# Kernel tuning notes

Hardware: AMD Instinct MI355X
Metric: run time of the kernel (lower is better)

## Reference

```python
"""Hybrid diffusion / flow-matching backbone: one inference step serving two request groups with the same weights.

Each trunk layer (DEPTH layers, identical structure, separate weights per layer) is a single mixer sub-layer:
  shift, scale, gate = split(SiLU(cond) @ ada_w + ada_b)        cond = c (latent) or c_ctx (context)
  h = RMSNorm(x) * (1 + scale) + shift
  z = h @ in_w  -> columns [hyena v,x1,x2 | NA q,k,v | S5 u | SiLU gate paths (MIX)]
  y = concat(Hyena order-2 long conv, 2-D neighbourhood attention, bidirectional S5 + GLU) * SiLU(gate paths)
  x = x + gate * (y @ out_w)
followed by one final RMSNorm.
Context tokens read only context tokens; latent tokens read all context tokens (cached K/V,
cached final S5 scan states) plus latent tokens. Hyena treats context and latent as separate sequences.

Inputs:
  x_prompt (BATCH, SEQ, D_MODEL)           context tokens of new requests
  x_sample (DEC_BATCH, DEC_SEQ, D_MODEL)   noisy latent tokens (grid rows = DEC_SEQ // GRID_W)
  cache_k, cache_v (DEC_BATCH, DEPTH, NA_HEADS, PAST_LEN, NA_HEAD_DIM)   context keys / values
  state_s5_re, state_s5_im (DEC_BATCH, DEPTH, 2, S5_GROUPS, S5_STATE)    final context S5 states
      (axis 2: 0 = forward scan, 1 = backward scan)
  c (DEC_BATCH, D_MODEL), c_ctx (D_MODEL,), then the weights.
Returns (y_prompt, y_sample, new_cache_k, new_cache_v, new_state_s5_re, new_state_s5_im):
  y_prompt (BATCH, SEQ, D_MODEL), y_sample (DEC_BATCH, DEC_SEQ, D_MODEL),
  new_cache_k, new_cache_v (BATCH, DEPTH, NA_HEADS, SEQ, NA_HEAD_DIM),
  new_state_s5_re, new_state_s5_im (BATCH, DEPTH, 2, S5_GROUPS, S5_STATE).
"""
import math
import jax, jax.numpy as jnp
from jax import lax
import numpy as np

D_MODEL = 1024
BATCH = 32
SEQ = 256
DEPTH = 2
DEC_BATCH = 2
DEC_SEQ = 4096
PAST_LEN = 256

GRID_W = 64
MIX = D_MODEL
D_HY = D_MODEL // 4
D_NA = D_MODEL // 2
D_S5 = D_MODEL // 4
HYENA_ORDER = 2
HY_SHORT_CONV = 3
HY_BANDS = 16
HY_FEAT = 1 + 2 * HY_BANDS
HY_FILTER_HIDDEN = 64
HY_DECAY_SLOW = math.log(100.0) / 1.5
HY_DECAY_FAST = math.log(100.0) / 0.3
NA_HEAD_DIM = 64
NA_HEADS = D_NA // NA_HEAD_DIM
WIN_R_MAX = 8
WIN_C = 16
Q_COLS = 16
BAND = 32
N_COL_BLOCKS = GRID_W // Q_COLS
ROPE_BASE = 10000.0
ROPE_PAIRS = NA_HEAD_DIM // 4
Q_BLOCK = 128
S5_CH = 16
S5_GROUPS = D_S5 // S5_CH
S5_STATE = 64
S5_DT_MIN = 1e-3
S5_DT_MAX = 1e-1
IN_WIDTH = 3 * D_HY + 3 * D_NA + D_S5 + MIX
EPS = 1e-6
F32 = jnp.float32


def _rms_norm(x, g):
    x32 = x.astype(F32)
    y = x32 * lax.rsqrt(jnp.mean(x32 * x32, axis=-1, keepdims=True) + EPS)
    return (y * g.astype(F32)).astype(x.dtype)


def _pre(x, mod, norm_g, in_w):
    shift, scale, gate = jnp.split(mod, 3, axis=-1)
    h = _rms_norm(x, norm_g) * (1 + scale) + shift
    return h @ in_w, gate


def _split_proj(z):
    o1 = 3 * D_HY
    o2 = o1 + D_NA
    o3 = o2 + D_NA
    o4 = o3 + D_NA
    o5 = o4 + D_S5
    return jnp.split(z, [o1, o2, o3, o4, o5], axis=-1)


def _heads(t):
    b, l, _ = t.shape
    return t.reshape(b, l, NA_HEADS, NA_HEAD_DIM).transpose(0, 2, 1, 3)


def _merge(t):
    b, h, l, d = t.shape
    return t.transpose(0, 2, 1, 3).reshape(b, l, h * d)


def _post(x, y_hy, y_na, y_s5, g, res_gate, out_w):
    y = jnp.concatenate([y_hy, y_na, y_s5], axis=-1) * jax.nn.silu(g)
    return x + res_gate * (y @ out_w)


def _hyena_filter_spectra(L, f_w1, f_b1, f_w2, f_b2, f_freq, f_w3, decay):
    t = jnp.arange(L, dtype=F32) / L
    ang = 2.0 * jnp.pi * t[:, None] * jnp.arange(1, HY_BANDS + 1, dtype=F32)
    feat = jnp.concatenate([t[:, None], jnp.cos(ang), jnp.sin(ang)], axis=-1)
    freq = f_freq.astype(F32)
    h = jnp.sin(freq * (feat @ f_w1.astype(F32) + f_b1.astype(F32)))
    h = jnp.sin(freq * (h @ f_w2.astype(F32) + f_b2.astype(F32)))
    h = (h @ f_w3.astype(F32)) * jnp.exp(-t[:, None] * jnp.abs(decay.astype(F32)))
    h = h.reshape(L, HYENA_ORDER, 2, D_HY)
    h_fwd, h_bwd = h[:, :, 0], h[:, :, 1]
    taps = jnp.concatenate([h_fwd, jnp.zeros((1, HYENA_ORDER, D_HY), F32), h_bwd[:0:-1]], axis=0)
    taps = taps / jnp.sum(jnp.abs(taps), axis=0, keepdims=True)
    return jnp.fft.rfft(taps, axis=0)


def _fft_conv(u, spec):
    L = u.shape[1]
    U = jnp.fft.rfft(u, n=2 * L, axis=1)
    return jnp.fft.irfft(U * spec[None], n=2 * L, axis=1)[:, :L]


def _hyena(zh, lp):
    L = zh.shape[1]
    w = lp['hy_conv_w']
    pad = HY_SHORT_CONV // 2
    zp = jnp.pad(zh, ((0, 0), (pad, pad), (0, 0)))
    zc = lp['hy_conv_b'] + sum(zp[:, j:j + L] * w[j] for j in range(HY_SHORT_CONV))
    v, x1, x2 = jnp.split(zc.astype(F32), 3, axis=-1)
    spec = _hyena_filter_spectra(L, lp['hy_f_w1'], lp['hy_f_b1'], lp['hy_f_w2'], lp['hy_f_b2'],
                                 lp['hy_f_freq'], lp['hy_f_w3'], lp['hy_decay'])
    bias = lp['hy_bias'].astype(F32)
    z = v
    for o, gate in enumerate((x1, x2)):
        z = gate * (_fft_conv(z, spec[:, o]) + bias[o] * z)
    return z.astype(zh.dtype)


def _rotate(x, ang):
    cos = jnp.cos(ang).astype(x.dtype)
    sin = jnp.sin(ang).astype(x.dtype)
    x1, x2 = jnp.split(x, 2, axis=-1)
    return jnp.concatenate([x1 * cos - x2 * sin, x2 * cos + x1 * sin], axis=-1)


def _axial_rope(x):
    T = x.shape[-2]
    t = jnp.arange(T)
    row = (t // GRID_W).astype(F32)
    col = (t % GRID_W).astype(F32)
    inv = ROPE_BASE ** (-jnp.arange(ROPE_PAIRS, dtype=F32) / ROPE_PAIRS)
    xr, xc = jnp.split(x, 2, axis=-1)
    return jnp.concatenate([_rotate(xr, row[:, None] * inv), _rotate(xc, col[:, None] * inv)], axis=-1)


def _dense_attention(q, k, v):
    b, h, L, d = q.shape
    scale = d ** -0.5
    qb = jnp.moveaxis(q.reshape(b, h, L // Q_BLOCK, Q_BLOCK, d), 2, 0)

    def blk(qi):
        s = jnp.einsum('bhqd,bhkd->bhqk', qi, k, preferred_element_type=F32) * scale
        p = jax.nn.softmax(s, axis=-1).astype(v.dtype)
        return jnp.einsum('bhqk,bhkd->bhqd', p, v)

    o = lax.map(blk, qb)
    return jnp.moveaxis(o, 0, 2).reshape(b, h, L, d)


def _band_tables():
    qcol = np.arange(GRID_W).reshape(N_COL_BLOCKS, Q_COLS)
    cstart = np.clip(qcol - WIN_C // 2, 0, GRID_W - WIN_C)
    bstart = np.clip(qcol[:, 0] - WIN_C // 2, 0, GRID_W - BAND)
    bcol = bstart[:, None] + np.arange(BAND)
    off = bcol[:, None, :] - qcol[:, :, None]
    valid = (bcol[:, None, :] >= cstart[:, :, None]) & (bcol[:, None, :] < cstart[:, :, None] + WIN_C)
    col_idx = np.clip(off, -(WIN_C - 1), WIN_C - 1) + (WIN_C - 1)
    return bcol, col_idx, valid


def _na_latent(q_rot, q_raw, k_rot, v, k_ctx, v_ctx, rpb):
    b, h, T, d = q_rot.shape
    R = T // GRID_W
    wr = min(WIN_R_MAX, R)
    scale = d ** -0.5
    bcol, col_idx, valid = _band_tables()
    kg = k_rot.reshape(b, h, R, GRID_W, d)
    vg = v.reshape(b, h, R, GRID_W, d)

    def per_row(a):
        return jnp.moveaxis(a.reshape(b, h, R, N_COL_BLOCKS, Q_COLS, d), 2, 0)

    valid_j = jnp.asarray(valid)[:, :, None, :]
    rpb_cols = rpb.astype(F32)[:, :, col_idx]

    def row_block(args):
        r, qr, qc = args
        rs = jnp.clip(r - wr // 2, 0, R - wr)
        kb = lax.dynamic_slice_in_dim(kg, rs, wr, axis=2)[:, :, :, bcol]
        vb = lax.dynamic_slice_in_dim(vg, rs, wr, axis=2)[:, :, :, bcol]
        s_win = jnp.einsum('bhnqd,bhrnkd->bhnqrk', qr, kb, preferred_element_type=F32) * scale
        row_idx = rs + jnp.arange(wr) - r + (WIN_R_MAX - 1)
        bias = jnp.take(rpb_cols, row_idx, axis=1).transpose(0, 2, 3, 1, 4)
        s_win = jnp.where(valid_j, s_win + bias, -jnp.inf)
        s_win = s_win.reshape(b, h, N_COL_BLOCKS, Q_COLS, wr * BAND)
        s_ctx = jnp.einsum('bhnqd,bhld->bhnql', qc, k_ctx, preferred_element_type=F32) * scale
        p = jax.nn.softmax(jnp.concatenate([s_win, s_ctx], axis=-1), axis=-1).astype(v.dtype)
        p_win = p[..., :wr * BAND].reshape(b, h, N_COL_BLOCKS, Q_COLS, wr, BAND)
        p_ctx = p[..., wr * BAND:]
        o = (jnp.einsum('bhnqrk,bhrnkd->bhnqd', p_win, vb)
             + jnp.einsum('bhnql,bhld->bhnqd', p_ctx, v_ctx))
        return o.reshape(b, h, GRID_W, d)

    out = lax.map(row_block, (jnp.arange(R), per_row(q_rot), per_row(q_raw)))
    return jnp.moveaxis(out, 0, 2).reshape(b, h, T, d)


def _diag_scan(lam_bar, bu, s0):
    a = jnp.broadcast_to(lam_bar, bu.shape)

    def combine(left, right):
        return left[0] * right[0], right[0] * left[1] + right[1]

    a_cum, s = lax.associative_scan(combine, (a, bu), axis=1)
    return s + a_cum * s0[:, None]


def _s5(u, s0_re, s0_im, lp):
    b, L, _ = u.shape
    u32 = u.astype(F32)
    ug = u32.reshape(b, L, S5_GROUPS, S5_CH).astype(jnp.complex64)
    lam = lax.complex(lp['s5_a_re'].astype(F32), lp['s5_a_im'].astype(F32))
    dt = jnp.exp(lp['s5_log_dt'].astype(F32))[..., None]
    lam_bar = jnp.exp(lam * dt)
    b_mat = lax.complex(lp['s5_b_re'].astype(F32), lp['s5_b_im'].astype(F32))
    b_bar = ((lam_bar - 1.0) / lam)[..., None] * b_mat
    c_mat = lax.complex(lp['s5_c_re'].astype(F32), lp['s5_c_im'].astype(F32))
    s0 = lax.complex(s0_re.astype(F32), s0_im.astype(F32))
    bu = jnp.einsum('blgc,egpc->eblgp', ug, b_bar)
    s_f = _diag_scan(lam_bar[0], bu[0], s0[:, 0])
    s_b = _diag_scan(lam_bar[1], bu[1][:, ::-1], s0[:, 1])[:, ::-1]
    y = (jnp.einsum('blgp,gcp->blgc', s_f, c_mat[0])
         + jnp.einsum('blgp,gcp->blgc', s_b, c_mat[1])).real
    y = y.reshape(b, L, D_S5) + lp['s5_d'].astype(F32) * u32
    y = jax.nn.gelu(y)
    y = y * jax.nn.sigmoid(y @ lp['s5_glu_w'].astype(F32) + lp['s5_glu_b'].astype(F32))
    fin = jnp.stack([s_f[:, -1], s_b[:, 0]], axis=1)
    return y.astype(u.dtype), fin.real.astype(u.dtype), fin.imag.astype(u.dtype)


def _context_layer(x, mod, lp):
    b = x.shape[0]
    z, res_gate = _pre(x, mod, lp['norm_g'], lp['in_w'])
    zh, q, k, v, su, g = _split_proj(z)
    y_hy = _hyena(zh, lp)
    qh, kh, vh = _heads(q), _heads(k), _heads(v)
    y_na = _merge(_dense_attention(qh, kh, vh))
    s0 = jnp.zeros((b, 2, S5_GROUPS, S5_STATE), F32)
    y_s5, fin_re, fin_im = _s5(su, s0, s0, lp)
    x = _post(x, y_hy, y_na, y_s5, g, res_gate, lp['out_w'])
    return x, kh, vh, fin_re, fin_im


def _latent_layer(x, mod, k_ctx, v_ctx, s0_re, s0_im, lp):
    z, res_gate = _pre(x, mod, lp['norm_g'], lp['in_w'])
    zh, q, k, v, su, g = _split_proj(z)
    y_hy = _hyena(zh, lp)
    qh, kh, vh = _heads(q), _heads(k), _heads(v)
    y_na = _merge(_na_latent(_axial_rope(qh), qh, _axial_rope(kh), vh, k_ctx, v_ctx, lp['na_rpb']))
    y_s5, _, _ = _s5(su, s0_re, s0_im, lp)
    return _post(x, y_hy, y_na, y_s5, g, res_gate, lp['out_w'])


def setup_inputs(seed: int = 0) -> dict:
    key = jax.random.key(seed)
    ks = jax.random.split(key, 35)

    def nrm(i, shape, s=1.0):
        return jax.random.normal(ks[i], shape, F32) * s

    decay_base = jnp.concatenate(
        [jnp.linspace(HY_DECAY_SLOW, HY_DECAY_FAST, D_HY, dtype=F32)] * (HYENA_ORDER * 2))
    return {
        'x_prompt': nrm(0, (BATCH, SEQ, D_MODEL)),
        'x_sample': nrm(1, (DEC_BATCH, DEC_SEQ, D_MODEL)),
        'cache_k': nrm(2, (DEC_BATCH, DEPTH, NA_HEADS, PAST_LEN, NA_HEAD_DIM)),
        'cache_v': nrm(3, (DEC_BATCH, DEPTH, NA_HEADS, PAST_LEN, NA_HEAD_DIM)),
        'state_s5_re': nrm(4, (DEC_BATCH, DEPTH, 2, S5_GROUPS, S5_STATE), 0.1),
        'state_s5_im': nrm(5, (DEC_BATCH, DEPTH, 2, S5_GROUPS, S5_STATE), 0.1),
        'c': nrm(6, (DEC_BATCH, D_MODEL)),
        'c_ctx': nrm(7, (D_MODEL,)),
        'norm_g': 1.0 + nrm(8, (DEPTH, D_MODEL), 0.02),
        'ada_w': nrm(9, (DEPTH, D_MODEL, 3 * D_MODEL), D_MODEL ** -0.5),
        'ada_b': nrm(10, (DEPTH, 3 * D_MODEL), 0.02),
        'in_w': nrm(11, (DEPTH, D_MODEL, IN_WIDTH), D_MODEL ** -0.5),
        'out_w': nrm(12, (DEPTH, MIX, D_MODEL), MIX ** -0.5),
        'hy_conv_w': nrm(13, (DEPTH, HY_SHORT_CONV, 3 * D_HY), HY_SHORT_CONV ** -0.5),
        'hy_conv_b': nrm(14, (DEPTH, 3 * D_HY), 0.02),
        'hy_f_w1': nrm(15, (DEPTH, HY_FEAT, HY_FILTER_HIDDEN), HY_FEAT ** -0.5),
        'hy_f_b1': nrm(16, (DEPTH, HY_FILTER_HIDDEN), 0.1),
        'hy_f_w2': nrm(17, (DEPTH, HY_FILTER_HIDDEN, HY_FILTER_HIDDEN), HY_FILTER_HIDDEN ** -0.5),
        'hy_f_b2': nrm(18, (DEPTH, HY_FILTER_HIDDEN), 0.1),
        'hy_f_freq': 1.0 + nrm(19, (DEPTH, HY_FILTER_HIDDEN), 0.02),
        'hy_f_w3': nrm(20, (DEPTH, HY_FILTER_HIDDEN, HYENA_ORDER * 2 * D_HY), HY_FILTER_HIDDEN ** -0.5),
        'hy_decay': decay_base[None] + nrm(21, (DEPTH, HYENA_ORDER * 2 * D_HY), 0.05),
        'hy_bias': nrm(22, (DEPTH, HYENA_ORDER, D_HY)),
        'na_rpb': nrm(23, (DEPTH, NA_HEADS, 2 * WIN_R_MAX - 1, 2 * WIN_C - 1), 0.1),
        's5_a_re': -0.5 + nrm(24, (DEPTH, 2, S5_GROUPS, S5_STATE), 0.01),
        's5_a_im': jnp.pi * jnp.arange(S5_STATE, dtype=F32) + nrm(25, (DEPTH, 2, S5_GROUPS, S5_STATE), 0.01),
        's5_log_dt': jax.random.uniform(ks[26], (DEPTH, 2, S5_GROUPS), F32,
                                        minval=math.log(S5_DT_MIN), maxval=math.log(S5_DT_MAX)),
        's5_b_re': nrm(27, (DEPTH, 2, S5_GROUPS, S5_STATE, S5_CH), (2 * S5_CH) ** -0.5),
        's5_b_im': nrm(28, (DEPTH, 2, S5_GROUPS, S5_STATE, S5_CH), (2 * S5_CH) ** -0.5),
        's5_c_re': nrm(29, (DEPTH, 2, S5_GROUPS, S5_CH, S5_STATE), S5_STATE ** -0.5),
        's5_c_im': nrm(30, (DEPTH, 2, S5_GROUPS, S5_CH, S5_STATE), S5_STATE ** -0.5),
        's5_d': nrm(31, (DEPTH, D_S5)),
        's5_glu_w': nrm(32, (DEPTH, D_S5, D_S5), D_S5 ** -0.5),
        's5_glu_b': nrm(33, (DEPTH, D_S5), 0.02),
        'final_norm_g': 1.0 + nrm(34, (D_MODEL,), 0.02),
    }


def reference(x_prompt, x_sample, cache_k, cache_v, state_s5_re, state_s5_im, c, c_ctx,
              norm_g, ada_w, ada_b, in_w, out_w, hy_conv_w, hy_conv_b, hy_f_w1, hy_f_b1,
              hy_f_w2, hy_f_b2, hy_f_freq, hy_f_w3, hy_decay, hy_bias, na_rpb,
              s5_a_re, s5_a_im, s5_log_dt, s5_b_re, s5_b_im, s5_c_re, s5_c_im, s5_d,
              s5_glu_w, s5_glu_b, final_norm_g):
    xp = x_prompt
    xs = x_sample
    new_k, new_v, new_re, new_im = [], [], [], []
    for l in range(DEPTH):
        lp = {
            'norm_g': norm_g[l], 'in_w': in_w[l], 'out_w': out_w[l],
            'hy_conv_w': hy_conv_w[l], 'hy_conv_b': hy_conv_b[l],
            'hy_f_w1': hy_f_w1[l], 'hy_f_b1': hy_f_b1[l], 'hy_f_w2': hy_f_w2[l], 'hy_f_b2': hy_f_b2[l],
            'hy_f_freq': hy_f_freq[l], 'hy_f_w3': hy_f_w3[l], 'hy_decay': hy_decay[l], 'hy_bias': hy_bias[l],
            'na_rpb': na_rpb[l],
            's5_a_re': s5_a_re[l], 's5_a_im': s5_a_im[l], 's5_log_dt': s5_log_dt[l],
            's5_b_re': s5_b_re[l], 's5_b_im': s5_b_im[l], 's5_c_re': s5_c_re[l], 's5_c_im': s5_c_im[l],
            's5_d': s5_d[l], 's5_glu_w': s5_glu_w[l], 's5_glu_b': s5_glu_b[l],
        }
        mod_ctx = (jax.nn.silu(c_ctx) @ ada_w[l] + ada_b[l])[None, None, :]
        xp, kc, vc, fre, fim = _context_layer(xp, mod_ctx, lp)
        new_k.append(kc)
        new_v.append(vc)
        new_re.append(fre)
        new_im.append(fim)
        mod_lat = (jax.nn.silu(c) @ ada_w[l] + ada_b[l])[:, None, :]
        xs = _latent_layer(xs, mod_lat, cache_k[:, l], cache_v[:, l],
                           state_s5_re[:, l], state_s5_im[:, l], lp)
    y_prompt = _rms_norm(xp, final_norm_g)
    y_sample = _rms_norm(xs, final_norm_g)
    new_cache_k = jnp.stack(new_k, axis=1)
    new_cache_v = jnp.stack(new_v, axis=1)
    new_state_s5_re = jnp.stack(new_re, axis=1)
    new_state_s5_im = jnp.stack(new_im, axis=1)
    return (y_prompt, y_sample, new_cache_k, new_cache_v, new_state_s5_re, new_state_s5_im)
```

## Files before the change

### kernel.hip

```cpp
#include <hip/hip_runtime.h>
#include <hip/hip_cooperative_groups.h>
#include <cstdio>
namespace cg = cooperative_groups;

typedef unsigned short u16;
using bf16x8 = __attribute__((ext_vector_type(8))) short;
using f32x4 = __attribute__((ext_vector_type(4))) float;
using f32x16 = __attribute__((ext_vector_type(16))) float;
using u32x4 = __attribute__((ext_vector_type(4))) unsigned;
using u32x2 = __attribute__((ext_vector_type(2))) unsigned;

struct KArgs { const float* in[35]; float* out; char* ws; };
struct Params {
  const unsigned long long* tab;
  __device__ __forceinline__ unsigned long long get(int i) const {
    unsigned long long v = tab[i];
    unsigned lo = __builtin_amdgcn_readfirstlane((unsigned)v), hi = __builtin_amdgcn_readfirstlane((unsigned)(v >> 32));
    return ((unsigned long long)hi << 32) | lo;
  }
  __device__ __forceinline__ const float* in(int i) const { return (const float*)get(i); }
  __device__ __forceinline__ float* out() const { return (float*)get(35); }
  __device__ __forceinline__ char* ws() const { return (char*)get(36); }
};

constexpr size_t OFF_MOD   = 0;
constexpr size_t OFF_WINT  = OFF_MOD   + 73728;
constexpr size_t OFF_WOUTT = OFF_WINT  + 14680064;
constexpr size_t OFF_GLUT  = OFF_WOUTT + 4194304;
constexpr size_t OFF_HBF   = OFF_GLUT  + 262144;
constexpr size_t OFF_Z     = OFF_HBF   + 33554432;
constexpr size_t OFF_QROT  = OFF_Z     + 117440512;
constexpr size_t OFF_VT    = OFF_QROT  + 8388608;
constexpr size_t OFF_TAPS  = OFF_VT    + 16777216;
constexpr size_t TAPS_LAYER = 8388608 + 524288;
constexpr size_t OFF_PSUM  = OFF_TAPS  + 2 * TAPS_LAYER;
constexpr size_t PSUM_LAYER = (128 + 8) * 1024 * 4;
constexpr size_t OFF_CKB   = OFF_PSUM  + 2 * PSUM_LAYER;
constexpr size_t OFF_CVT   = OFF_CKB   + 1048576;
constexpr size_t OFF_ROPE  = OFF_CVT   + 1048576;
constexpr size_t OFF_S5KK  = OFF_ROPE  + 8192;
constexpr size_t OFF_S5E   = OFF_S5KK  + 1048576;
constexpr size_t OFF_S5G   = OFF_S5E   + 8388608;
constexpr size_t OFF_YG    = OFF_S5G   + 8388608;
constexpr size_t OFF_EU    = OFF_YG    + 8388608;
constexpr size_t OFF_SIN   = OFF_EU    + 8388608;
constexpr size_t OFF_BAR   = OFF_SIN   + 4194304;
constexpr size_t OFF_CTR   = OFF_BAR   + 16384;
constexpr size_t WS_TOTAL  = OFF_CTR   + 4096;

constexpr int ZW = 3584;
constexpr size_t OUT_K = 16777216, OUT_V = 25165824, OUT_SRE = 33554432, OUT_SIM = 33685504;
constexpr int LDS_BYTES = 40960;
#ifndef REP_P0
#define REP_P0 1
#endif
#ifndef REP_GIN
#define REP_GIN 1
#endif
#ifndef REP_MIX
#define REP_MIX 1
#endif

__device__ __forceinline__ int opq_v(int x) { asm volatile("" : "+v"(x)); return x; }
__device__ __forceinline__ int opq_s(int x) { asm volatile("" : "+s"(x)); return x; }
__device__ __forceinline__ u16 f2bf(float f) { unsigned u = __float_as_uint(f); u += 0x7fffu + ((u >> 16) & 1u); return (u16)(u >> 16); }
__device__ __forceinline__ float bf2f(u16 h) { return __uint_as_float(((unsigned)h) << 16); }
__device__ __forceinline__ unsigned pack2(float a, float b) { return (unsigned)f2bf(a) | ((unsigned)f2bf(b) << 16); }
__device__ __forceinline__ float silu_f(float x) { return x / (1.f + __expf(-x)); }
__device__ __forceinline__ float warp_sum(float v) { for (int o = 32; o > 0; o >>= 1) v += __shfl_xor(v, o); return v; }
__device__ __forceinline__ f32x16 mfma32(bf16x8 a, bf16x8 b, f32x16 c) { return __builtin_amdgcn_mfma_f32_32x32x16_bf16(a, b, c, 0, 0, 0); }
__device__ __forceinline__ f32x4 mfma16(bf16x8 a, bf16x8 b, f32x4 c) { return __builtin_amdgcn_mfma_f32_16x16x32_bf16(a, b, c, 0, 0, 0); }
__device__ __forceinline__ bf16x8 ld16(const u16* p) { return *reinterpret_cast<const bf16x8*>(p); }
__device__ __forceinline__ bf16x8 zero8() { bf16x8 z = {0, 0, 0, 0, 0, 0, 0, 0}; return z; }
__device__ __forceinline__ float bfl(unsigned w) { return __uint_as_float(w << 16); }
__device__ __forceinline__ float bfh(unsigned w) { return __uint_as_float(w & 0xffff0000u); }

__device__ __forceinline__ const float* xrow(const Params& p, int l, int row) {
  if (l == 0) return row < 8192 ? p.in(0) + (size_t)row * 1024 : p.in(1) + (size_t)(row - 8192) * 1024;
  return p.out() + (size_t)row * 1024;
}
__device__ __forceinline__ int cond_of(int row) { return row < 8192 ? 0 : 1 + ((row - 8192) >> 12); }


#define XB_TMO      128
#define XB_XCNT(j)  (256  + 64 * (j))
#define XB_XSUB(j)  (1280 + 64 * (j))
#define XB_XGEN(j)  (2304 + 64 * (j))
#define XB_TOP      3328
#define XB_TOPGEN   3392
#define XCD_BAR_WORDS 3456
#define XB_SPIN_CAP (1u << 22)
#define LAS __attribute__((address_space(3)))
__device__ __forceinline__ unsigned xb_ld(unsigned* p)              { return __hip_atomic_load(p, __ATOMIC_RELAXED, __HIP_MEMORY_SCOPE_AGENT); }
__device__ __forceinline__ unsigned xb_add(unsigned* p, unsigned v) { return __hip_atomic_fetch_add(p, v, __ATOMIC_RELAXED, __HIP_MEMORY_SCOPE_AGENT); }
__device__ __forceinline__ unsigned xb_xcc_id() { return (unsigned)__builtin_amdgcn_s_getreg((3 << 11) | 20) & 0xFu; }
#define XB_SPIN(cond, bar) do { unsigned _sp = 0; while (cond) { __builtin_amdgcn_s_sleep(1); \
    if ((++_sp & 255u) == 0u) { if (xb_ld(&(bar)[XB_TMO])) break; if (_sp > XB_SPIN_CAP) { atomicAdd(&(bar)[XB_TMO], 1u); break; } } } } while (0)
struct XcdBarrier { unsigned* bar; unsigned x; volatile LAS unsigned* st; };
__device__ __forceinline__ XcdBarrier xcd_barrier_post(unsigned* bar, volatile LAS unsigned* st) {
    XcdBarrier b; b.bar = bar; b.x = xb_xcc_id(); b.st = st;
    if (threadIdx.x == 0) (void)xb_add(&bar[XB_XCNT(b.x)], 1u);
    return b;
}
__device__ __forceinline__ void xcd_barrier_complete(unsigned* bar, unsigned x, unsigned& nloc, unsigned& nx) {
    const unsigned G = gridDim.x * gridDim.y * gridDim.z;
    unsigned sum, cnt, mine, sp = 0u;
    for (;;) {
        sum = 0u; cnt = 0u; mine = 0u;
#pragma unroll
        for (unsigned j = 0; j < 16; ++j) { const unsigned c = xb_ld(&bar[XB_XCNT(j)]); sum += c; cnt += (c > 0u) ? 1u : 0u; mine = (j == x) ? c : mine; }
        if (sum == G) break;
        __builtin_amdgcn_s_sleep(1);
        if ((++sp & 255u) == 0u) { if (xb_ld(&bar[XB_TMO])) break; if (sp > XB_SPIN_CAP) { atomicAdd(&bar[XB_TMO], 1u); break; } }
    }
    nloc = mine > 0u ? mine : 1u; nx = cnt > 0u ? cnt : 1u;
}
__device__ __forceinline__ void xcd_barrier(const XcdBarrier& b) {
    asm volatile("s_waitcnt vmcnt(0)" ::: "memory");
    __syncthreads();
    if (threadIdx.x == 0) {
        unsigned* bar = b.bar;
        __builtin_amdgcn_s_waitcnt(0);
        unsigned nloc = b.st[0], nx = b.st[1];
        if (nloc == 0u) { xcd_barrier_complete(bar, b.x, nloc, nx); b.st[0] = nloc; b.st[1] = nx; }
        const unsigned old = xb_add(&bar[XB_XSUB(b.x)], 1u);
        const unsigned gen = old / nloc;
        if (old + 1u == (gen + 1u) * nloc) {
            __builtin_amdgcn_fence(__ATOMIC_RELEASE, "agent");
            asm volatile("s_waitcnt vmcnt(0)" ::: "memory");
            const unsigned og = xb_add(&bar[XB_TOP], 1u);
            const unsigned tg = og / nx;
            if (og + 1u == (tg + 1u) * nx) xb_add(&bar[XB_TOPGEN], 1u);
            else XB_SPIN(xb_ld(&bar[XB_TOPGEN]) == tg, bar);
            __builtin_amdgcn_fence(__ATOMIC_ACQUIRE, "agent");
            xb_add(&bar[XB_XGEN(b.x)], 1u);
            asm volatile("s_waitcnt vmcnt(0)" ::: "memory");
        } else {
            XB_SPIN(xb_ld(&bar[XB_XGEN(b.x)]) == gen, bar);
            __builtin_amdgcn_fence(__ATOMIC_ACQUIRE, "agent");
            asm volatile("s_waitcnt vmcnt(0)" ::: "memory");
        }
    }
    __syncthreads();
}
__device__ __forceinline__ int next_item(unsigned* ctr, char* smem) {
  volatile int* slot = (volatile int*)(smem + LDS_BYTES + 496);
  __syncthreads();
  if (threadIdx.x == 0) *slot = (int)xb_add(ctr, 1u);
  __syncthreads();
  return *slot;
}

__device__ __forceinline__ void p0_mod(const Params& p, int item, float* lds) {
  const int TIDX = opq_v(threadIdx.x);
  int l = item / 48, n0 = (item % 48) * 64;
  int col = TIDX & 63, ks = TIDX >> 6;
  const float* W = p.in(9) + (size_t)l * 1024 * 3072;
  const float* cc = p.in(6);
  const float* cx = p.in(7);
  float a0 = 0, a1 = 0, a2 = 0;
  for (int k = ks * 256; k < ks * 256 + 256; ++k) {
    float w = W[(size_t)k * 3072 + n0 + col];
    a0 += silu_f(cx[k]) * w; a1 += silu_f(cc[k]) * w; a2 += silu_f(cc[1024 + k]) * w;
  }
  lds[(ks * 3 + 0) * 64 + col] = a0; lds[(ks * 3 + 1) * 64 + col] = a1; lds[(ks * 3 + 2) * 64 + col] = a2;
  __syncthreads();
  if (TIDX < 192) {
    int cnd = TIDX >> 6;
    float s = 0;
    for (int q = 0; q < 4; ++q) s += lds[(q * 3 + cnd) * 64 + col];
    ((float*)(p.ws() + OFF_MOD))[(l * 3 + cnd) * 3072 + n0 + col] = s + p.in(10)[l * 3072 + n0 + col];
  }
  __syncthreads();
}

__device__ __forceinline__ void p0_tr(const float* src, int ldsrc, u16* dst, int lddst, int k0, int n0, float* lds) {
  const int TIDX = opq_v(threadIdx.x);
  for (int e = TIDX; e < 4096; e += 256) { int kk = e >> 6, nn = e & 63; lds[kk * 65 + nn] = src[(size_t)(k0 + kk) * ldsrc + n0 + nn]; }
  __syncthreads();
  for (int e = TIDX; e < 4096; e += 256) { int nn = e >> 6, kk = e & 63; dst[(size_t)(n0 + nn) * lddst + k0 + kk] = f2bf(lds[kk * 65 + nn]); }
  __syncthreads();
}

__device__ __forceinline__ void p0_filter(const Params& p, int l, int lsel, int chunk, float* lds) {
  const int TIDX = opq_v(threadIdx.x);
  const int L = lsel ? 4096 : 256;
  const int t0 = chunk * 32;
  float* feat = lds;
  float* h1 = lds + 1056;
  float* h2 = h1 + 2048;
  const float* w1 = p.in(15) + l * 33 * 64; const float* b1 = p.in(16) + l * 64;
  const float* w2 = p.in(17) + l * 64 * 64; const float* b2 = p.in(18) + l * 64;
  const float* fq = p.in(19) + l * 64;
  const float* w3 = p.in(20) + (size_t)l * 64 * 1024;
  const float* dec = p.in(21) + l * 1024;
  for (int e = TIDX; e < 32 * 33; e += 256) {
    int r = e / 33, f = e % 33; int ti = t0 + r; float v;
    if (f == 0) v = (float)ti / (float)L;
    else {
      int band = f <= 16 ? f : f - 16;
      int rem = (ti * band) % L;
      float ang = 6.283185307179586f * ((float)rem / (float)L);
      v = f <= 16 ? cosf(ang) : sinf(ang);
    }
    feat[e] = v;
  }
  __syncthreads();
  for (int e = TIDX; e < 2048; e += 256) {
    int r = e >> 6, j = e & 63; float s = b1[j];
    for (int f = 0; f < 33; ++f) s += feat[r * 33 + f] * w1[f * 64 + j];
    h1[e] = sinf(fq[j] * s);
  }
  __syncthreads();
  for (int e = TIDX; e < 2048; e += 256) {
    int r = e >> 6, j = e & 63; float s = b2[j];
    for (int k = 0; k < 64; ++k) s += h1[r * 64 + k] * w2[k * 64 + j];
    h2[e] = sinf(fq[j] * s);
  }
  __syncthreads();
  u16* taps = (u16*)(p.ws() + OFF_TAPS + l * TAPS_LAYER + (lsel ? 0 : 8388608));
  float* psum = (float*)(p.ws() + OFF_PSUM + l * PSUM_LAYER) + (lsel ? 0 : 128 * 1024) + chunk * 1024;
  for (int q = 0; q < 4; ++q) {
    int col = q * 256 + TIDX;
    float w[64];
#pragma unroll
    for (int k = 0; k < 64; ++k) w[k] = w3[k * 1024 + col];
    float ad = fabsf(dec[col]);
    bool isb = (col & 256) != 0;
    float asum = 0;
    for (int r8 = 0; r8 < 4; ++r8) {
      unsigned pk[4];
#pragma unroll
      for (int rr = 0; rr < 8; ++rr) {
        int r = r8 * 8 + rr;
        float s = 0;
#pragma unroll
        for (int k = 0; k < 64; ++k) s += h2[r * 64 + k] * w[k];
        int ti = t0 + r;
        s *= __expf(-((float)ti / (float)L) * ad);
        if (!(isb && ti == 0)) asum += fabsf(s);
        u16 hb = f2bf(s);
        if (rr & 1) pk[rr >> 1] |= ((unsigned)hb) << 16; else pk[rr >> 1] = hb;
      }
      u32x4 v = {pk[0], pk[1], pk[2], pk[3]};
      *reinterpret_cast<u32x4*>(taps + (size_t)col * L + t0 + r8 * 8) = v;
    }
    psum[col] = asum;
  }
  __syncthreads();
}

__device__ __forceinline__ void p0_s5(const Params& p, int l, int g, int dir, float* lds) {
  const int TIDX = opq_v(threadIdx.x);
  float2* pw = (float2*)lds;
  float2* bb = pw + 33 * 64;
  float2* cm = bb + 1024;
  const int base = ((l * 2 + dir) * 16 + g);
  const float dt = expf(p.in(26)[base]);
  const int tid = TIDX;
  for (int e = tid; e < 33 * 64; e += 256) {
    int m = e >> 6, pp = e & 63;
    float ar = p.in(24)[base * 64 + pp], ai = p.in(25)[base * 64 + pp];
    float mag = expf(ar * dt * (float)m);
    float ang = ai * dt;
    double angm = (double)ang * (double)m;
    double tw = angm * 0.15915494309189535;
    tw -= floor(tw);
    float a = (float)(tw * 6.283185307179586);
    float sn, cs; sincosf(a, &sn, &cs);
    pw[e] = make_float2(mag * cs, mag * sn);
  }
  for (int e = tid; e < 1024; e += 256) {
    int pp = e >> 4, c = e & 15;
    float ar = p.in(24)[base * 64 + pp], ai = p.in(25)[base * 64 + pp];
    float mag = expf(ar * dt); float sn, cs; sincosf(ai * dt, &sn, &cs);
    float nr = mag * cs - 1.f, ni = mag * sn;
    float den = ar * ar + ai * ai;
    float qr = (nr * ar + ni * ai) / den, qi = (ni * ar - nr * ai) / den;
    float br = p.in(27)[(size_t)base * 1024 + e], bi = p.in(28)[(size_t)base * 1024 + e];
    bb[e] = make_float2(qr * br - qi * bi, qr * bi + qi * br);
    int c2 = e >> 6, p2 = e & 63;
    cm[e] = make_float2(p.in(29)[(size_t)base * 1024 + c2 * 64 + p2], p.in(30)[(size_t)base * 1024 + c2 * 64 + p2]);
  }
  __syncthreads();
  const int lg = l * 16 + g;
  u16* KK = (u16*)(p.ws() + OFF_S5KK) + ((size_t)lg * 2 + dir) * 8192;
  for (int e = tid; e < 8192; e += 256) {
    int m = e >> 8, c = (e >> 4) & 15, c2 = e & 15;
    float s = 0;
    for (int pp = 0; pp < 64; ++pp) {
      float2 C = cm[c * 64 + pp], W = pw[m * 64 + pp], B = bb[pp * 16 + c2];
      float tr = C.x * W.x - C.y * W.y, ti = C.x * W.y + C.y * W.x;
      s += tr * B.x - ti * B.y;
    }
    KK[e] = f2bf(s);
  }
  u16* E = (u16*)(p.ws() + OFF_S5E) + (size_t)lg * 256 * 512;
  for (int e = tid; e < 64 * 512; e += 256) {
    int pp = e >> 9, k = e & 511, j = k >> 4, c2 = k & 15;
    float2 W = pw[(dir == 0 ? 31 - j : j) * 64 + pp], B = bb[pp * 16 + c2];
    float vr = W.x * B.x - W.y * B.y, vi = W.x * B.y + W.y * B.x;
    E[(size_t)(dir * 128 + pp) * 512 + k] = f2bf(vr);
    E[(size_t)(dir * 128 + 64 + pp) * 512 + k] = f2bf(vi);
  }
  u16* G = (u16*)(p.ws() + OFF_S5G) + (size_t)lg * 512 * 256;
  for (int e = tid; e < 512 * 64; e += 256) {
    int row = e >> 6, pp = e & 63, i = row >> 4, c = row & 15;
    float2 C = cm[c * 64 + pp], W = pw[(dir == 0 ? i + 1 : 32 - i) * 64 + pp];
    float tr = C.x * W.x - C.y * W.y, ti = C.x * W.y + C.y * W.x;
    G[(size_t)row * 256 + dir * 128 + pp] = f2bf(tr);
    G[(size_t)row * 256 + dir * 128 + 64 + pp] = f2bf(-ti);
  }
  __syncthreads();
}

__device__ __forceinline__ void p0_cache(const Params& p, int item) {
  const int TIDX = opq_v(threadIdx.x);
  int l = item >> 4, b = (item >> 3) & 1, h = item & 7;
  const float* ck = p.in(2) + ((size_t)((b * 2 + l) * 8 + h)) * 16384;
  const float* cv = p.in(3) + ((size_t)((b * 2 + l) * 8 + h)) * 16384;
  u16* ok = (u16*)(p.ws() + OFF_CKB) + (size_t)item * 16384;
  u16* ov = (u16*)(p.ws() + OFF_CVT) + (size_t)item * 16384;
  for (int e = TIDX; e < 16384; e += 256) {
    ok[e] = f2bf(ck[e]);
    int d = e >> 8, key = e & 255;
    ov[e] = f2bf(cv[key * 64 + d]);
  }
}

__device__ __forceinline__ void phase0(const Params& p, float* lds) {
  const int TIDX = opq_v(threadIdx.x);
  const int BIDX = opq_s(blockIdx.x);
  const int N_FILT = 272, N_S5 = 64, N_MOD = 96, N_WIN = 1792, N_WOUT = 512, N_GLU = 32, N_CACHE = 32, N_ROPE = 1;
  const int total = N_FILT + N_S5 + N_MOD + N_WIN + N_WOUT + N_GLU + N_CACHE + N_ROPE;
  if (BIDX == 0) { unsigned* bz = (unsigned*)(p.ws() + OFF_BAR); for (int e = TIDX; e < (16384 + 4096) / 4; e += 256) bz[e] = 0u; }
  for (int it = BIDX; it < total; it += gridDim.x) {
    int i = it;
    if (i < N_FILT) {
      int l = i / 136, r = i % 136;
      if (r < 128) p0_filter(p, l, 1, r, lds); else p0_filter(p, l, 0, r - 128, lds);
      continue;
    }
    i -= N_FILT;
    if (i < N_S5) { p0_s5(p, i >> 5, (i >> 1) & 15, i & 1, lds); continue; }
    i -= N_S5;
    if (i < N_MOD) { p0_mod(p, i, lds); continue; }
    i -= N_MOD;
    if (i < N_WIN) {
      int l = i / 896, r = i % 896;
      p0_tr(p.in(11) + (size_t)l * 1024 * 3584, 3584, (u16*)(p.ws() + OFF_WINT) + (size_t)l * 3584 * 1024, 1024, (r / 56) * 64, (r % 56) * 64, lds);
      continue;
    }
    i -= N_WIN;
    if (i < N_WOUT) {
      int l = i >> 8, r = i & 255;
      p0_tr(p.in(12) + (size_t)l * 1024 * 1024, 1024, (u16*)(p.ws() + OFF_WOUTT) + (size_t)l * 1024 * 1024, 1024, (r >> 4) * 64, (r & 15) * 64, lds);
      continue;
    }
    i -= N_WOUT;
    if (i < N_GLU) {
      int l = i >> 4, r = i & 15;
      p0_tr(p.in(32) + (size_t)l * 65536, 256, (u16*)(p.ws() + OFF_GLUT) + (size_t)l * 65536, 256, (r >> 2) * 64, (r & 3) * 64, lds);
      continue;
    }
    i -= N_GLU;
    if (i < N_CACHE) { p0_cache(p, i); continue; }
    float2* tab = (float2*)(p.ws() + OFF_ROPE);
    for (int e = TIDX; e < 1024; e += 256) {
      int pos = e >> 4, k = e & 15;
      float inv = expf(-(float)k * (9.210340371976184f / 16.f));
      float sn, cs; sincosf((float)pos * inv, &sn, &cs);
      tab[e] = make_float2(cs, sn);
    }
  }
}

__device__ __forceinline__ void phase_prenorm(const Params& p, int l) {
  const int TIDX = opq_v(threadIdx.x);
  const int BIDX = opq_s(blockIdx.x);
  const float* mod = (const float*)(p.ws() + OFF_MOD) + l * 3 * 3072;
  const float* ng = p.in(8) + l * 1024;
  u16* hbf = (u16*)(p.ws() + OFF_HBF);
  int wave = TIDX >> 6, lane = TIDX & 63;
  for (int row = BIDX * 4 + wave; row < 16384; row += gridDim.x * 4) {
    const float* x = xrow(p, l, row);
    const float* md = mod + cond_of(row) * 3072;
    float4 v[4]; float ss = 0;
#pragma unroll
    for (int i = 0; i < 4; ++i) { v[i] = *(const float4*)(x + i * 256 + lane * 4); ss += v[i].x * v[i].x + v[i].y * v[i].y + v[i].z * v[i].z + v[i].w * v[i].w; }
    ss = warp_sum(ss);
    float rstd = rsqrtf(ss * (1.f / 1024.f) + 1e-6f);
#pragma unroll
    for (int i = 0; i < 4; ++i) {
      int col = i * 256 + lane * 4;
      float4 g = *(const float4*)(ng + col), sh = *(const float4*)(md + col), sc = *(const float4*)(md + 1024 + col);
      float h0 = v[i].x * rstd * g.x * (1.f + sc.x) + sh.x;
      float h1 = v[i].y * rstd * g.y * (1.f + sc.y) + sh.y;
      float h2 = v[i].z * rstd * g.z * (1.f + sc.z) + sh.z;
      float h3 = v[i].w * rstd * g.w * (1.f + sc.w) + sh.w;
      u32x2 o = {pack2(h0, h1), pack2(h2, h3)};
      *reinterpret_cast<u32x2*>(hbf + (size_t)row * 1024 + col) = o;
    }
  }
}

__device__ __forceinline__ void phase_finalnorm(const Params& p) {
  const int TIDX = opq_v(threadIdx.x);
  const int BIDX = opq_s(blockIdx.x);
  const float* ng = p.in(34);
  int wave = TIDX >> 6, lane = TIDX & 63;
  for (int row = BIDX * 4 + wave; row < 16384; row += gridDim.x * 4) {
    float* x = p.out() + (size_t)row * 1024;
    float4 v[4]; float ss = 0;
#pragma unroll
    for (int i = 0; i < 4; ++i) { v[i] = *(const float4*)(x + i * 256 + lane * 4); ss += v[i].x * v[i].x + v[i].y * v[i].y + v[i].z * v[i].z + v[i].w * v[i].w; }
    ss = warp_sum(ss);
    float rstd = rsqrtf(ss * (1.f / 1024.f) + 1e-6f);
#pragma unroll
    for (int i = 0; i < 4; ++i) {
      int col = i * 256 + lane * 4;
      float4 g = *(const float4*)(ng + col);
      float4 o = make_float4(v[i].x * rstd * g.x, v[i].y * rstd * g.y, v[i].z * rstd * g.z, v[i].w * rstd * g.w);
      *(float4*)(x + col) = o;
    }
  }
}

template <bool SWAP>
__device__ __forceinline__ void gemm_mainloop(const u16* __restrict__ A, const u16* __restrict__ Bt, int m0, int n0, char* smem, f32x4 (&acc)[4][4]) {
  const int tid = opq_v(threadIdx.x), lane = tid & 63, wid = tid >> 6, wm = wid >> 1, wn = wid & 1, fr = lane & 15, fq = lane >> 4;
  char* sA = smem; char* sB = smem + 16384;
  for (int kt = 0; kt < 16; ++kt) {
#pragma unroll
    for (int i = 0; i < 4; ++i) {
      int pch = i * 256 + tid; int r = pch >> 3, cp = pch & 7; int c = cp ^ ((r >> 1) & 7);
      __builtin_amdgcn_global_load_lds((const unsigned*)(A + (size_t)(m0 + r) * 1024 + kt * 64 + c * 8), (__attribute__((address_space(3))) unsigned*)(sA + pch * 16), 16, 0, 0);
      __builtin_amdgcn_global_load_lds((const unsigned*)(Bt + (size_t)(n0 + r) * 1024 + kt * 64 + c * 8), (__attribute__((address_space(3))) unsigned*)(sB + pch * 16), 16, 0, 0);
    }
    __syncthreads();
#pragma unroll
    for (int ks = 0; ks < 2; ++ks) {
      bf16x8 xa[4], wb[4];
#pragma unroll
      for (int t = 0; t < 4; ++t) {
        int c = ks * 4 + fq;
        int r = wm * 64 + t * 16 + fr;
        xa[t] = *(const bf16x8*)(sA + (r * 8 + (c ^ ((r >> 1) & 7))) * 16);
        int rn = wn * 64 + t * 16 + fr;
        wb[t] = *(const bf16x8*)(sB + (rn * 8 + (c ^ ((rn >> 1) & 7))) * 16);
      }
#pragma unroll
      for (int mt = 0; mt < 4; ++mt)
#pragma unroll
        for (int nt = 0; nt < 4; ++nt)
          acc[mt][nt] = SWAP ? mfma16(wb[nt], xa[mt], acc[mt][nt]) : mfma16(xa[mt], wb[nt], acc[mt][nt]);
    }
    __syncthreads();
  }
}

__device__ __forceinline__ void phase_gemm_in(const Params& p, int l, char* smem) {
  const int TIDX = opq_v(threadIdx.x);
  const int BIDX = opq_s(blockIdx.x);
  const u16* A = (const u16*)(p.ws() + OFF_HBF);
  const u16* Bt = (const u16*)(p.ws() + OFF_WINT) + (size_t)l * 3584 * 1024;
  u16* z = (u16*)(p.ws() + OFF_Z);
  u16* qrot = (u16*)(p.ws() + OFF_QROT);
  u16* vT = (u16*)(p.ws() + OFF_VT);
  const float2* tab = (const float2*)(p.ws() + OFF_ROPE);
  const int lane = TIDX & 63, wid = TIDX >> 6, wm = wid >> 1, wn = wid & 1, fr = lane & 15, fq = lane >> 4;
  for (int tile = BIDX; tile < 128 * 28; tile += gridDim.x) {
    int m0 = (tile / 28) * 128, n0 = (tile % 28) * 128;
    f32x4 acc[4][4];
#pragma unroll
    for (int a = 0; a < 4; ++a)
#pragma unroll
      for (int b = 0; b < 4; ++b) acc[a][b] = f32x4{0.f, 0.f, 0.f, 0.f};
    const bool vtile = n0 >= 1792 && n0 < 2304;
    if (vtile) {
      gemm_mainloop<false>(A, Bt, m0, n0, smem, acc);
#pragma unroll
      for (int mt = 0; mt < 4; ++mt)
#pragma unroll
        for (int nt = 0; nt < 4; ++nt) {
          int m = m0 + wm * 64 + mt * 16 + fq * 4, n = n0 + wn * 64 + nt * 16 + fr - 1792;
          f32x4 v = acc[mt][nt];
          u32x2 o = {pack2(v[0], v[1]), pack2(v[2], v[3])};
          *reinterpret_cast<u32x2*>(vT + (size_t)n * 16384 + m) = o;
          if (m0 < 8192) {
            int b = m >> 8, t = m & 255, head = n >> 6, d = n & 63;
            float* o2 = p.out() + OUT_V + ((size_t)((b * 2 + l) * 8 + head) * 256 + t) * 64 + d;
            o2[0] = v[0]; o2[64] = v[1]; o2[128] = v[2]; o2[192] = v[3];
          }
        }
    } else {
      gemm_mainloop<true>(A, Bt, m0, n0, smem, acc);
      const int nbase = n0 + wn * 64;
      const bool lat = m0 >= 8192;
      const bool isq = nbase >= 768 && nbase < 1280, isk = nbase >= 1280 && nbase < 1792;
#pragma unroll
      for (int mt = 0; mt < 4; ++mt) {
        int m = m0 + wm * 64 + mt * 16 + fr;
        if (!(lat && isk)) {
#pragma unroll
          for (int nt = 0; nt < 4; ++nt) {
            f32x4 v = acc[mt][nt];
            u32x2 o = {pack2(v[0], v[1]), pack2(v[2], v[3])};
            *reinterpret_cast<u32x2*>(z + (size_t)m * ZW + nbase + nt * 16 + fq * 4) = o;
          }
        }
        if (!lat && isk) {
          int b = m >> 8, t = m & 255, head = (nbase - 1280) >> 6;
          float* o2 = p.out() + OUT_K + ((size_t)((b * 2 + l) * 8 + head) * 256 + t) * 64 + fq * 4;
#pragma unroll
          for (int nt = 0; nt < 4; ++nt) *(float4*)(o2 + nt * 16) = make_float4(acc[mt][nt][0], acc[mt][nt][1], acc[mt][nt][2], acc[mt][nt][3]);
        }
        if (lat && (isq || isk)) {
          int ml = (m - 8192) & 4095; int prow = ml >> 6, pcol = ml & 63;
          f32x4 r[4];
#pragma unroll
          for (int j = 0; j < 4; ++j) {
            float2 a = tab[prow * 16 + fq * 4 + j], b = tab[pcol * 16 + fq * 4 + j];
            float x1 = acc[mt][0][j], x2 = acc[mt][1][j];
            r[0][j] = x1 * a.x - x2 * a.y; r[1][j] = x2 * a.x + x1 * a.y;
            x1 = acc[mt][2][j]; x2 = acc[mt][3][j];
            r[2][j] = x1 * b.x - x2 * b.y; r[3][j] = x2 * b.x + x1 * b.y;
          }
          u16* dst = isq ? qrot + (size_t)(m - 8192) * 512 + (nbase - 768) + fq * 4 : z + (size_t)m * ZW + nbase + fq * 4;
#pragma unroll
          for (int nt = 0; nt < 4; ++nt) {
            u32x2 o = {pack2(r[nt][0], r[nt][1]), pack2(r[nt][2], r[nt][3])};
            *reinterpret_cast<u32x2*>(dst + nt * 16) = o;
          }
        }
      }
    }
  }
}

__device__ __forceinline__ void phase_gemm_out(const Params& p, int l, char* smem) {
  const int TIDX = opq_v(threadIdx.x);
  const int BIDX = opq_s(blockIdx.x);
  const u16* A = (const u16*)(p.ws() + OFF_HBF);
  const u16* Bt = (const u16*)(p.ws() + OFF_WOUTT) + (size_t)l * 1024 * 1024;
  const float* mod = (const float*)(p.ws() + OFF_MOD) + l * 3 * 3072;
  const int lane = TIDX & 63, wid = TIDX >> 6, wm = wid >> 1, wn = wid & 1, fr = lane & 15, fq = lane >> 4;
  for (int tile = BIDX; tile < 128 * 8; tile += gridDim.x) {
    int m0 = (tile >> 3) * 128, n0 = (tile & 7) * 128;
    f32x4 acc[4][4];
#pragma unroll
    for (int a = 0; a < 4; ++a)
#pragma unroll
      for (int b = 0; b < 4; ++b) acc[a][b] = f32x4{0.f, 0.f, 0.f, 0.f};
    gemm_mainloop<true>(A, Bt, m0, n0, smem, acc);
#pragma unroll
    for (int mt = 0; mt < 4; ++mt) {
      int m = m0 + wm * 64 + mt * 16 + fr;
      const float* xr = xrow(p, l, m);
      const float* gate = mod + cond_of(m) * 3072 + 2048;
#pragma unroll
      for (int nt = 0; nt < 4; ++nt) {
        int n = n0 + wn * 64 + nt * 16 + fq * 4;
        float4 x = *(const float4*)(xr + n), g = *(const float4*)(gate + n);
        f32x4 v = acc[mt][nt];
        *(float4*)(p.out() + (size_t)m * 1024 + n) = make_float4(x.x + g.x * v[0], x.y + g.y * v[1], x.z + g.z * v[2], x.w + g.w * v[3]);
      }
    }
  }
}

struct AttState { float m, l; f32x16 o0, o1; };

__device__ __forceinline__ void attn_tile(const f32x16& s, AttState& st, const u16* vt, size_t vstride, int lane) {
  float mx = s[0];
#pragma unroll
  for (int i = 1; i < 16; ++i) mx = fmaxf(mx, s[i]);
  mx = fmaxf(mx, __shfl_xor(mx, 32));
  float mn = fmaxf(st.m, mx);
  float alpha = __expf(st.m - mn);
  float pv[16]; float ps = 0;
#pragma unroll
  for (int i = 0; i < 16; ++i) { pv[i] = __expf(s[i] - mn); ps += pv[i]; }
  st.l = st.l * alpha + ps; st.m = mn;
#pragma unroll
  for (int i = 0; i < 16; ++i) { st.o0[i] *= alpha; st.o1[i] *= alpha; }
  const int d = lane & 31, h = lane >> 5;
#pragma unroll
  for (int sp = 0; sp < 2; ++sp) {
    u32x4 pw = {pack2(pv[8 * sp], pv[8 * sp + 1]), pack2(pv[8 * sp + 2], pv[8 * sp + 3]), pack2(pv[8 * sp + 4], pv[8 * sp + 5]), pack2(pv[8 * sp + 6], pv[8 * sp + 7])};
    bf16x8 pf = __builtin_bit_cast(bf16x8, pw);
    const u16* v0 = vt + (size_t)d * vstride + 16 * sp + 4 * h;
    u32x2 a0 = *reinterpret_cast<const u32x2*>(v0), a1 = *reinterpret_cast<const u32x2*>(v0 + 8);
    u32x4 va = {a0[0], a0[1], a1[0], a1[1]};
    st.o0 = mfma32(__builtin_bit_cast(bf16x8, va), pf, st.o0);
    const u16* v1 = v0 + 32 * vstride;
    u32x2 b0 = *reinterpret_cast<const u32x2*>(v1), b1 = *reinterpret_cast<const u32x2*>(v1 + 8);
    u32x4 vb = {b0[0], b0[1], b1[0], b1[1]};
    st.o1 = mfma32(__builtin_bit_cast(bf16x8, vb), pf, st.o1);
  }
}

__device__ __forceinline__ void attn_finish(AttState& st, const u16* z, u16* ybf, int tok, int head, int lane) {
  float lt = st.l + __shfl_xor(st.l, 32);
  float inv = 1.f / lt;
  const int h = lane >> 5;
#pragma unroll
  for (int dt = 0; dt < 2; ++dt)
#pragma unroll
    for (int rg = 0; rg < 4; ++rg) {
      int d0 = dt * 32 + 8 * rg + 4 * h;
      u32x2 gg = *reinterpret_cast<const u32x2*>(z + (size_t)tok * ZW + 2560 + 256 + head * 64 + d0);
      float o[4];
#pragma unroll
      for (int i = 0; i < 4; ++i) o[i] = (dt ? st.o1[4 * rg + i] : st.o0[4 * rg + i]) * inv;
      o[0] *= silu_f(bfl(gg[0])); o[1] *= silu_f(bfh(gg[0])); o[2] *= silu_f(bfl(gg[1])); o[3] *= silu_f(bfh(gg[1]));
      u32x2 ov = {pack2(o[0], o[1]), pack2(o[2], o[3])};
      *reinterpret_cast<u32x2*>(ybf + (size_t)tok * 1024 + 256 + head * 64 + d0) = ov;
    }
}

__device__ __forceinline__ void attn_ctx_item(const Params& p, int item) {
  const int TIDX = opq_v(threadIdx.x);
  const int b = item >> 3, head = item & 7;
  const u16* z = (const u16*)(p.ws() + OFF_Z);
  const u16* vT = (const u16*)(p.ws() + OFF_VT);
  u16* ybf = (u16*)(p.ws() + OFF_HBF);
  const int lane = TIDX & 63, wid = TIDX >> 6, r = lane & 31, h = lane >> 5;
  const int tok0 = b * 256;
  for (int pass = 0; pass < 2; ++pass) {
    const int qt = wid + 4 * pass;
    const int qtok = tok0 + qt * 32 + r;
    bf16x8 qf[4];
#pragma unroll
    for (int ks = 0; ks < 4; ++ks) qf[ks] = ld16(z + (size_t)qtok * ZW + 768 + head * 64 + ks * 16 + 8 * h);
    AttState st; st.m = -1e30f; st.l = 0.f;
#pragma unroll
    for (int i = 0; i < 16; ++i) { st.o0[i] = 0.f; st.o1[i] = 0.f; }
    for (int kt = 0; kt < 8; ++kt) {
      f32x16 s;
#pragma unroll
      for (int i = 0; i < 16; ++i) s[i] = 0.f;
      const u16* kp = z + (size_t)(tok0 + kt * 32 + r) * ZW + 1280 + head * 64 + 8 * h;
#pragma unroll
      for (int ks = 0; ks < 4; ++ks) s = mfma32(ld16(kp + ks * 16), qf[ks], s);
#pragma unroll
      for (int i = 0; i < 16; ++i) s[i] *= 0.125f;
      attn_tile(s, st, vT + (size_t)(head * 64) * 16384 + tok0 + kt * 32, 16384, lane);
    }
    attn_finish(st, z, ybf, qtok, head, lane);
  }
}

__device__ __forceinline__ void attn_lat_item(const Params& p, int l, int item) {
  const int TIDX = opq_v(threadIdx.x);
  const int b = item >> 8, head = (item >> 5) & 7, rp = item & 31;
  const u16* z = (const u16*)(p.ws() + OFF_Z);
  const u16* vT = (const u16*)(p.ws() + OFF_VT);
  const u16* qrot = (const u16*)(p.ws() + OFF_QROT);
  u16* ybf = (u16*)(p.ws() + OFF_HBF);
  const int lane = TIDX & 63, wid = TIDX >> 6, r = lane & 31, h = lane >> 5;
  const int grow = rp * 2 + (wid >> 1), qt = wid & 1;
  const int qc = qt * 32 + r;
  const int ltok = b * 4096 + grow * 64 + qc;
  const int qtok = 8192 + ltok;
  AttState st; st.m = -1e30f; st.l = 0.f;
#pragma unroll
  for (int i = 0; i < 16; ++i) { st.o0[i] = 0.f; st.o1[i] = 0.f; }
  {
    bf16x8 qf[4];
#pragma unroll
    for (int ks = 0; ks < 4; ++ks) qf[ks] = ld16(z + (size_t)qtok * ZW + 768 + head * 64 + ks * 16 + 8 * h);
    const u16* ck = (const u16*)(p.ws() + OFF_CKB) + (size_t)((l * 2 + b) * 8 + head) * 16384;
    const u16* cv = (const u16*)(p.ws() + OFF_CVT) + (size_t)((l * 2 + b) * 8 + head) * 16384;
    for (int kt = 0; kt < 8; ++kt) {
      f32x16 s;
#pragma unroll
      for (int i = 0; i < 16; ++i) s[i] = 0.f;
      const u16* kp = ck + (size_t)(kt * 32 + r) * 64 + 8 * h;
#pragma unroll
      for (int ks = 0; ks < 4; ++ks) s = mfma32(ld16(kp + ks * 16), qf[ks], s);
#pragma unroll
      for (int i = 0; i < 16; ++i) s[i] *= 0.125f;
      attn_tile(s, st, cv + kt * 32, 256, lane);
    }
  }
  {
    bf16x8 qf[4];
#pragma unroll
    for (int ks = 0; ks < 4; ++ks) qf[ks] = ld16(qrot + (size_t)ltok * 512 + head * 64 + ks * 16 + 8 * h);
    const float* rpb = p.in(23) + (size_t)(l * 8 + head) * 15 * 31;
    int rs = grow - 4; rs = rs < 0 ? 0 : (rs > 56 ? 56 : rs);
    int cstart = qc - 8; cstart = cstart < 0 ? 0 : (cstart > 48 ? 48 : cstart);
    for (int wi = 0; wi < 8; ++wi) {
      const int kr = rs + wi;
      const float* rb = rpb + (kr - grow + 7) * 31;
      for (int hf = 0; hf < 2; ++hf) {
        const int ktok = 8192 + b * 4096 + kr * 64 + hf * 32;
        f32x16 s;
#pragma unroll
        for (int i = 0; i < 16; ++i) s[i] = 0.f;
        const u16* kp = z + (size_t)(ktok + r) * ZW + 1280 + head * 64 + 8 * h;
#pragma unroll
        for (int ks = 0; ks < 4; ++ks) s = mfma32(ld16(kp + ks * 16), qf[ks], s);
#pragma unroll
        for (int i = 0; i < 16; ++i) {
          int kc = hf * 32 + (i & 3) + 8 * (i >> 2) + 4 * h;
          bool valid = kc >= cstart && kc < cstart + 16;
          int ci = kc - qc + 15; ci = ci < 0 ? 0 : (ci > 30 ? 30 : ci);
          float bias = rb[ci];
          s[i] = valid ? s[i] * 0.125f + bias : -INFINITY;
        }
        attn_tile(s, st, vT + (size_t)(head * 64) * 16384 + ktok, 16384, lane);
      }
    }
  }
  attn_finish(st, z, ybf, qtok, head, lane);
}

__device__ __forceinline__ float hy_zc(const u16* zcol, int t, int L, float w0, float w1, float w2, float bias) {
  float a = bias + w1 * bf2f(zcol[(size_t)t * ZW]);
  if (t > 0) a += w0 * bf2f(zcol[(size_t)(t - 1) * ZW]);
  if (t < L - 1) a += w2 * bf2f(zcol[(size_t)(t + 1) * ZW]);
  return a;
}

__device__ __forceinline__ void hyena_lat_item(const Params& p, int l, int ch, char* smem) {
  const int TIDX = opq_v(threadIdx.x);
  u16* Hs = (u16*)smem;
  u16* UR = (u16*)(smem + 18432);
  float* red = (float*)(smem + 18432 + 16960);
  const u16* z = (const u16*)(p.ws() + OFF_Z);
  u16* ybf = (u16*)(p.ws() + OFF_HBF);
  const u16* taps = (const u16*)(p.ws() + OFF_TAPS + l * TAPS_LAYER);
  const float* psum = (const float*)(p.ws() + OFF_PSUM + l * PSUM_LAYER);
  const float* cw = p.in(13) + l * 3 * 768; const float* cb = p.in(14) + l * 768;
  const int tid = TIDX, lane = tid & 63, wid = tid >> 6;
  {
    int o = tid >> 7, idx = tid & 127;
    float s = psum[idx * 1024 + o * 512 + ch] + psum[idx * 1024 + o * 512 + 256 + ch];
    s = warp_sum(s);
    if (lane == 0) red[wid] = s;
  }
  {
    float w0 = cw[ch], w1 = cw[768 + ch], w2 = cw[1536 + ch], bs = cb[ch];
    for (int e = tid; e < 2 * 4240; e += 256) {
      int b = e / 4240, i = e % 4240; int t = 4159 - i;
      float v = 0.f;
      if (t >= 0 && t < 4096) v = hy_zc(z + (size_t)(8192 + b * 4096) * ZW + ch, t, 4096, w0, w1, w2, bs);
      UR[e] = f2bf(v);
    }
  }
  __syncthreads();
  const int bsel = wid >> 1, chalf = wid & 1;
  const int r = lane & 31, g = lane >> 5;
  const int c = chalf * 32 + r;
  for (int o = 0; o < 2; ++o) {
    const float inv = 1.f / (red[o * 2] + red[o * 2 + 1]);
    const u16* tf = taps + (size_t)(o * 512 + ch) * 4096;
    const u16* tb = taps + (size_t)(o * 512 + 256 + ch) * 4096;
    for (int i = tid; i < 8192; i += 256) {
      float v = 0.f;
      if (i >= 4096) v = bf2f(tf[i - 4096]); else if (i > 0) v = bf2f(tb[4096 - i]);
      Hs[i + 8 * (i >> 6)] = f2bf(v * inv);
    }
    __syncthreads();
    f32x16 acc0, acc1;
#pragma unroll
    for (int i = 0; i < 16; ++i) { acc0[i] = 0.f; acc1[i] = 0.f; }
    {
      const int start0 = 63 - c + 8 * g;
      const unsigned sh = (start0 & 1) * 16;
      const unsigned* bp = (const unsigned*)(UR + bsel * 4240 + (start0 & ~1));
      for (int ks = 0; ks < 260; ++ks) {
        const unsigned* q = bp + ks * 8;
        unsigned d0 = q[0], d1 = q[1], d2 = q[2], d3 = q[3], d4 = q[4];
        u32x4 bw = {__builtin_amdgcn_alignbit(d1, d0, sh), __builtin_amdgcn_alignbit(d2, d1, sh), __builtin_amdgcn_alignbit(d3, d2, sh), __builtin_amdgcn_alignbit(d4, d3, sh)};
        bf16x8 bf = __builtin_bit_cast(bf16x8, bw);
        int x = 16 * ks + 8 * g;
        int pos0 = 72 * (r + (x >> 6)) + (x & 63);
        bf16x8 a0 = ld16(Hs + pos0);
        bf16x8 a1 = ld16(Hs + pos0 + 72 * 32);
        acc0 = mfma32(a0, bf, acc0);
        acc1 = mfma32(a1, bf, acc1);
      }
    }
    const int gcol = o == 0 ? 256 + ch : 512 + ch;
    const float w0 = cw[gcol], w1 = cw[768 + gcol], w2 = cw[1536 + gcol], bs = cb[gcol];
    const float hb = p.in(22)[(l * 2 + o) * 256 + ch];
    const u16* zg = z + (size_t)(8192 + bsel * 4096) * ZW + gcol;
#pragma unroll
    for (int i0 = 0; i0 < 32; i0 += 4) {
#pragma unroll
      for (int ii = 0; ii < 4; ++ii) {
        const int i = i0 + ii;
        int row = (i & 3) + 8 * ((i & 15) >> 2) + 4 * g + 32 * (i >> 4);
        int t = 64 * row + c;
        asm volatile("" : "+v"(t));
        float conv = i < 16 ? acc0[i & 15] : acc1[i & 15];
        float uv = bf2f(UR[bsel * 4240 + 4159 - t]);
        float xg = hy_zc(zg, t, 4096, w0, w1, w2, bs);
        float rv = xg * (conv + hb * uv);
        if (o == 1) {
          size_t tok = 8192 + bsel * 4096 + t;
          float gv = bf2f(z[tok * ZW + 2560 + ch]);
          ybf[tok * 1024 + ch] = f2bf(rv * silu_f(gv));
        }
        if (i < 16) acc0[i & 15] = rv; else acc1[i & 15] = rv;
      }
      __builtin_amdgcn_sched_barrier(0);
    }
    __syncthreads();
    if (o == 0) {
#pragma unroll
      for (int i = 0; i < 32; ++i) {
        int row = (i & 3) + 8 * ((i & 15) >> 2) + 4 * g + 32 * (i >> 4);
        int t = 64 * row + c;
        UR[bsel * 4240 + 4159 - t] = f2bf(i < 16 ? acc0[i & 15] : acc1[i & 15]);
      }
    }
    __syncthreads();
  }
}

__device__ __forceinline__ void hyena_ctx_item(const Params& p, int l, int item, char* smem) {
  const int TIDX = opq_v(threadIdx.x);
  const int b = item >> 6, cg4 = item & 63;
  const int tid = TIDX, lane = tid & 63, wid = tid >> 6;
  const int ch = cg4 * 4 + wid;
  float* Hs = (float*)smem + wid * 1024;
  float* U = Hs + 512;
  const u16* z = (const u16*)(p.ws() + OFF_Z);
  u16* ybf = (u16*)(p.ws() + OFF_HBF);
  const u16* taps = (const u16*)(p.ws() + OFF_TAPS + l * TAPS_LAYER + 8388608);
  const float* psum = (const float*)(p.ws() + OFF_PSUM + l * PSUM_LAYER) + 128 * 1024;
  const float* cw = p.in(13) + l * 3 * 768; const float* cb = p.in(14) + l * 768;
  const u16* zs = z + (size_t)(b * 256) * ZW;
  float vv[4];
  {
    float w0 = cw[ch], w1 = cw[768 + ch], w2 = cw[1536 + ch], bs = cb[ch];
#pragma unroll
    for (int i = 0; i < 4; ++i) { int t = lane + 64 * i; vv[i] = hy_zc(zs + ch, t, 256, w0, w1, w2, bs); U[t] = vv[i]; }
  }
  for (int o = 0; o < 2; ++o) {
    float s = 0.f;
    if (lane < 16) s = psum[(lane & 7) * 1024 + o * 512 + (lane >> 3) * 256 + ch];
    s = warp_sum(s);
    const float inv = 1.f / s;
    const u16* tf = taps + (size_t)(o * 512 + ch) * 256;
    const u16* tb = taps + (size_t)(o * 512 + 256 + ch) * 256;
    for (int idx = lane; idx < 512; idx += 64) {
      int off = idx - 255; float v = 0.f;
      if (idx < 511) v = off >= 0 ? bf2f(tf[off]) : bf2f(tb[-off]);
      Hs[idx] = v * inv;
    }
    __syncthreads();
    float acc[4] = {0.f, 0.f, 0.f, 0.f};
    for (int sidx = 0; sidx < 256; ++sidx) {
      float uu = U[sidx];
#pragma unroll
      for (int i = 0; i < 4; ++i) acc[i] += Hs[lane + 64 * i - sidx + 255] * uu;
    }
    const int gcol = o == 0 ? 256 + ch : 512 + ch;
    const float w0 = cw[gcol], w1 = cw[768 + gcol], w2 = cw[1536 + gcol], bs = cb[gcol];
    const float hb = p.in(22)[(l * 2 + o) * 256 + ch];
    float res[4];
#pragma unroll
    for (int i = 0; i < 4; ++i) {
      int t = lane + 64 * i;
      float xg = hy_zc(zs + gcol, t, 256, w0, w1, w2, bs);
      res[i] = xg * (acc[i] + hb * vv[i]);
    }
    __syncthreads();
    if (o == 0) {
#pragma unroll
      for (int i = 0; i < 4; ++i) { U[lane + 64 * i] = res[i]; vv[i] = res[i]; }
    } else {
#pragma unroll
      for (int i = 0; i < 4; ++i) {
        size_t tok = b * 256 + lane + 64 * i;
        float gv = bf2f(z[tok * ZW + 2560 + ch]);
        ybf[tok * 1024 + ch] = f2bf(res[i] * silu_f(gv));
      }
    }
    __syncthreads();
  }
}

__device__ __forceinline__ int s5_tokbase(int ss, int col) {
  if (ss < 2) return 8192 + ss * 4096 + 32 * col;
  return (16 * (ss - 2) + (col >> 3)) * 256 + 32 * (col & 7);
}

__device__ __forceinline__ void s5_item(const Params& p, int l, int item) {
  const int TIDX = opq_v(threadIdx.x);
  const int g = item >> 2, ss = item & 3;
  const int lg = l * 16 + g;
  const u16* z = (const u16*)(p.ws() + OFF_Z);
  const u16* E = (const u16*)(p.ws() + OFF_S5E) + (size_t)lg * 256 * 512;
  const u16* G = (const u16*)(p.ws() + OFF_S5G) + (size_t)lg * 512 * 256;
  const u16* KK = (const u16*)(p.ws() + OFF_S5KK) + (size_t)lg * 2 * 8192;
  float* Eu = (float*)(p.ws() + OFF_EU) + (size_t)item * 256 * 128;
  u16* Sin = (u16*)(p.ws() + OFF_SIN) + (size_t)item * 128 * 256;
  u16* yg = (u16*)(p.ws() + OFF_YG);
  const int tid = TIDX, lane = tid & 63, wid = tid >> 6, r = lane & 31, h = lane >> 5;
  const int col = wid * 32 + r;
  const int tb = s5_tokbase(ss, col);
  const u16* ub = z + (size_t)tb * ZW + 2304 + g * 16 + 8 * h;
  for (int half = 0; half < 2; ++half) {
    f32x16 acc[4];
#pragma unroll
    for (int a = 0; a < 4; ++a)
#pragma unroll
      for (int i = 0; i < 16; ++i) acc[a][i] = 0.f;
    for (int j = 0; j < 32; ++j) {
      bf16x8 uf = ld16(ub + (size_t)j * ZW);
#pragma unroll
      for (int rt = 0; rt < 4; ++rt) {
        bf16x8 ef = ld16(E + (size_t)(half * 128 + rt * 32 + r) * 512 + j * 16 + 8 * h);
        acc[rt] = mfma32(ef, uf, acc[rt]);
      }
    }
#pragma unroll
    for (int rt = 0; rt < 4; ++rt)
#pragma unroll
      for (int i = 0; i < 16; ++i) {
        int row = half * 128 + rt * 32 + (i & 3) + 8 * (i >> 2) + 4 * h;
        Eu[row * 128 + col] = acc[rt][i];
      }
  }
  __syncthreads();
  if (ss < 2) {
    if (tid < 128) {
      int dir = tid >> 6, pp = tid & 63;
      int base = (l * 2 + dir) * 16 + g;
      float dt = expf(p.in(26)[base]);
      float ar = p.in(24)[base * 64 + pp], ai = p.in(25)[base * 64 + pp];
      float mag = expf(ar * dt * 32.f);
      double tw = (double)(ai * dt) * 32.0 * 0.15915494309189535; tw -= floor(tw);
      float sn, cs; sincosf((float)(tw * 6.283185307179586), &sn, &cs);
      float lr = mag * cs, li = mag * sn;
      size_t sidx = ((size_t)((ss * 2 + l) * 2 + dir) * 16 + g) * 64 + pp;
      float sr = p.in(4)[sidx], si = p.in(5)[sidx];
      const float* er = Eu + (dir * 128 + pp) * 128; const float* ei = er + 64 * 128;
#pragma unroll 4
      for (int c4 = 0; c4 < 32; ++c4) {
        const int cb = dir == 0 ? c4 * 4 : 124 - c4 * 4;
        const float4 vr = *(const float4*)(er + cb), vi = *(const float4*)(ei + cb);
        const float rr[4] = {vr.x, vr.y, vr.z, vr.w}, ii[4] = {vi.x, vi.y, vi.z, vi.w};
#pragma unroll
        for (int q = 0; q < 4; ++q) {
          const int k = dir == 0 ? q : 3 - q;
          const int c2 = cb + k;
          Sin[c2 * 256 + dir * 128 + pp] = f2bf(sr); Sin[c2 * 256 + dir * 128 + 64 + pp] = f2bf(si);
          const float er_ = dir == 0 ? rr[q] : rr[3 - q], ei_ = dir == 0 ? ii[q] : ii[3 - q];
          float nr = lr * sr - li * si + er_, ni = lr * si + li * sr + ei_;
          sr = nr; si = ni;
        }
      }
    }
  } else {
    for (int e = tid; e < 2048; e += 256) {
      int sq = e >> 7, dir = (e >> 6) & 1, pp = e & 63;
      int base = (l * 2 + dir) * 16 + g;
      float dt = expf(p.in(26)[base]);
      float ar = p.in(24)[base * 64 + pp], ai = p.in(25)[base * 64 + pp];
      float mag = expf(ar * dt * 32.f);
      double tw = (double)(ai * dt) * 32.0 * 0.15915494309189535; tw -= floor(tw);
      float sn, cs; sincosf((float)(tw * 6.283185307179586), &sn, &cs);
      float lr = mag * cs, li = mag * sn;
      float sr = 0.f, si = 0.f;
      const float* er = Eu + (dir * 128 + pp) * 128; const float* ei = er + 64 * 128;
      for (int cc = 0; cc < 8; ++cc) {
        int c2 = sq * 8 + (dir == 0 ? cc : 7 - cc);
        Sin[c2 * 256 + dir * 128 + pp] = f2bf(sr); Sin[c2 * 256 + dir * 128 + 64 + pp] = f2bf(si);
        float nr = lr * sr - li * si + er[c2], ni = lr * si + li * sr + ei[c2];
        sr = nr; si = ni;
      }
      int bq = 16 * (ss - 2) + sq;
      size_t oidx = ((size_t)((bq * 2 + l) * 2 + dir) * 16 + g) * 64 + pp;
      p.out()[OUT_SRE + oidx] = sr; p.out()[OUT_SIM + oidx] = si;
    }
  }
  __syncthreads();
  const float* dsk = p.in(31) + l * 256 + g * 16;
  for (int rg = 0; rg < 4; ++rg) {
    f32x16 acc[4];
#pragma unroll
    for (int a = 0; a < 4; ++a)
#pragma unroll
      for (int i = 0; i < 16; ++i) acc[a][i] = 0.f;
    for (int j = 0; j < 32; ++j) {
      bf16x8 uf = ld16(ub + (size_t)j * ZW);
#pragma unroll
      for (int rt = 0; rt < 4; ++rt) {
        int i = 2 * (rg * 4 + rt) + (r >> 4), c = r & 15;
        int m = i - j;
        if (j <= 2 * (rg * 4 + rt) + 1) {
          bf16x8 f = zero8();
          if (m >= 0) f = ld16(KK + (size_t)m * 256 + c * 16 + 8 * h);
          acc[rt] = mfma32(f, uf, acc[rt]);
        }
        if (j >= 2 * (rg * 4 + rt)) {
          bf16x8 f = zero8();
          if (m <= 0) f = ld16(KK + 8192 + (size_t)(-m) * 256 + c * 16 + 8 * h);
          acc[rt] = mfma32(f, uf, acc[rt]);
        }
      }
    }
    for (int ks = 0; ks < 16; ++ks) {
      bf16x8 sf = ld16(Sin + (size_t)col * 256 + ks * 16 + 8 * h);
#pragma unroll
      for (int rt = 0; rt < 4; ++rt) {
        bf16x8 gf = ld16(G + (size_t)((rg * 4 + rt) * 32 + r) * 256 + ks * 16 + 8 * h);
        acc[rt] = mfma32(gf, sf, acc[rt]);
      }
    }
#pragma unroll
    for (int rt = 0; rt < 4; ++rt)
#pragma unroll
      for (int q = 0; q < 4; ++q) {
        int i = 2 * (rg * 4 + rt) + (q >> 1);
        int c0 = 8 * (q & 1) + 4 * h;
        size_t tok = tb + i;
        u32x2 uu = *reinterpret_cast<const u32x2*>(z + tok * ZW + 2304 + g * 16 + c0);
        float uvals[4] = {bfl(uu[0]), bfh(uu[0]), bfl(uu[1]), bfh(uu[1])};
        float o[4];
#pragma unroll
        for (int e = 0; e < 4; ++e) {
          float y = acc[rt][4 * q + e] + dsk[c0 + e] * uvals[e];
          float t3 = 0.7978845608028654f * (y + 0.044715f * y * y * y);
          o[e] = 0.5f * y * (1.f + tanhf(t3));
        }
        u32x2 ov = {pack2(o[0], o[1]), pack2(o[2], o[3])};
        *reinterpret_cast<u32x2*>(yg + tok * 256 + g * 16 + c0) = ov;
      }
  }
  __syncthreads();
}

__device__ __forceinline__ void glu_item(const Params& p, int l, int item) {
  const int TIDX = opq_v(threadIdx.x);
  const u16* yg = (const u16*)(p.ws() + OFF_YG);
  const u16* gT = (const u16*)(p.ws() + OFF_GLUT) + (size_t)l * 65536;
  const u16* z = (const u16*)(p.ws() + OFF_Z);
  u16* ybf = (u16*)(p.ws() + OFF_HBF);
  const float* gb = p.in(33) + l * 256;
  const int lane = TIDX & 63, wid = TIDX >> 6, r = lane & 31, h = lane >> 5;
  const int tok = item * 32 + r;
  f32x16 acc[2];
#pragma unroll
  for (int a = 0; a < 2; ++a)
#pragma unroll
    for (int i = 0; i < 16; ++i) acc[a][i] = 0.f;
  for (int ks = 0; ks < 16; ++ks) {
    bf16x8 yf = ld16(yg + (size_t)tok * 256 + ks * 16 + 8 * h);
#pragma unroll
    for (int rt = 0; rt < 2; ++rt) {
      bf16x8 wf = ld16(gT + (size_t)(wid * 64 + rt * 32 + r) * 256 + ks * 16 + 8 * h);
      acc[rt] = mfma32(wf, yf, acc[rt]);
    }
  }
#pragma unroll
  for (int rt = 0; rt < 2; ++rt)
#pragma unroll
    for (int q = 0; q < 4; ++q) {
      int n0 = wid * 64 + rt * 32 + 8 * q + 4 * h;
      u32x2 yy = *reinterpret_cast<const u32x2*>(yg + (size_t)tok * 256 + n0);
      u32x2 gg = *reinterpret_cast<const u32x2*>(z + (size_t)tok * ZW + 2560 + 768 + n0);
      float yv[4] = {bfl(yy[0]), bfh(yy[0]), bfl(yy[1]), bfh(yy[1])};
      float gv[4] = {bfl(gg[0]), bfh(gg[0]), bfl(gg[1]), bfh(gg[1])};
      float o[4];
#pragma unroll
      for (int e = 0; e < 4; ++e) {
        float v = acc[rt][4 * q + e] + gb[n0 + e];
        o[e] = yv[e] / (1.f + __expf(-v)) * silu_f(gv[e]);
      }
      u32x2 ov = {pack2(o[0], o[1]), pack2(o[2], o[3])};
      *reinterpret_cast<u32x2*>(ybf + (size_t)tok * 1024 + 768 + n0) = ov;
    }
}

__device__ __forceinline__ void phase_mixers(const Params& p, int l, char* smem) {
  const int N_HL = 256, N_S5 = 64, N_AL = 512, N_AC = 256, N_HC = 2048;
  const int total = N_HL + N_S5 + N_AL + N_AC + N_HC;
  unsigned* ctr = (unsigned*)(p.ws() + OFF_CTR) + 64 * l;
  for (;;) {
    int i = next_item(ctr, smem);
    if (i >= total) break;
    if (i < N_HL) { hyena_lat_item(p, l, i, smem); continue; }
    i -= N_HL;
    if (i < N_S5) { s5_item(p, l, i); continue; }
    i -= N_S5;
    if (i < N_AL) { attn_lat_item(p, l, i); continue; }
    i -= N_AL;
    if (i < N_AC) { attn_ctx_item(p, i); continue; }
    i -= N_AC;
    hyena_ctx_item(p, l, i, smem);
  }
}

__global__ void __launch_bounds__(256, 2) fwd_megakernel(KArgs ka) {
  __shared__ __attribute__((aligned(16))) char smem[LDS_BYTES + 512];
  cg::grid_group grid = cg::this_grid();
  {
    unsigned long long* t = (unsigned long long*)(smem + LDS_BYTES);
    if (threadIdx.x == 0) {
#pragma unroll
      for (int i = 0; i < 35; ++i) t[i] = (unsigned long long)ka.in[i];
      t[35] = (unsigned long long)ka.out; t[36] = (unsigned long long)ka.ws;
    }
    __syncthreads();
  }
  Params p; p.tab = (const unsigned long long*)(smem + LDS_BYTES);
  phase0(p, (float*)smem);
  grid.sync();
  volatile LAS unsigned* xst = (volatile LAS unsigned*)(smem + LDS_BYTES + 480);
  if (threadIdx.x == 0) { xst[0] = 0u; xst[1] = 0u; }
  __syncthreads();
  XcdBarrier xb = xcd_barrier_post((unsigned*)(p.ws() + OFF_BAR), xst);
#pragma unroll 1
  for (int l0 = 0; l0 < 2; ++l0) {
    const int l = opq_s(l0);
    phase_prenorm(p, l);
    xcd_barrier(xb);
    phase_gemm_in(p, l, smem);
    xcd_barrier(xb);
    phase_mixers(p, l, smem);
    xcd_barrier(xb);
    for (int it = blockIdx.x; it < 512; it += gridDim.x) glu_item(p, l, it);
    xcd_barrier(xb);
    phase_gemm_out(p, l, smem);
    xcd_barrier(xb);
  }
  phase_finalnorm(p);
}

extern "C" void kernel_launch(void* const* d_in, const int* in_sizes, int n_in, void* d_out, int out_size, void* d_ws, size_t ws_size, hipStream_t stream) {
  static int grid_blocks = 0;
  if (!grid_blocks) {
    int dev = 0, cus = 0, per_cu = 0;
    hipGetDevice(&dev);
    hipDeviceGetAttribute(&cus, hipDeviceAttributeMultiprocessorCount, dev);
    hipOccupancyMaxActiveBlocksPerMultiprocessor(&per_cu, fwd_megakernel, 256, 0);
    if (per_cu > 4) per_cu = 4;
    grid_blocks = cus * per_cu;
  }
  KArgs p{};
  for (int i = 0; i < 35; ++i) p.in[i] = (const float*)d_in[i];
  p.out = (float*)d_out;
  p.ws = (char*)d_ws;
  void* args[] = {&p};
  hipError_t e = hipLaunchCooperativeKernel((void*)fwd_megakernel, dim3(grid_blocks), dim3(256), args, 0, stream);
  if (e != hipSuccess) fprintf(stderr, "cooperative launch failed: %s (grid %d)\n", hipGetErrorString(e), grid_blocks);
}
```

Before: 1.936 ms.

## Restructure mixers into sub-phases with S5 GEMM tiles, transposed z layout, vectorized prep

Several changes land together. The S5 mixer is split into tiled GEMM steps (gemm1, scan, gemm3) that run through the generic LDS mainloop, and phase_mixers becomes three barrier-separated sub-phases. The z buffer is narrowed by writing the hyena and gate columns to separate transposed buffers. Attention K/V loads are split into prefetchable fragments, and phase0 setup (modulation matvec, filter, S5 kernel build) gets vectorization and finer work splitting. Together these aim to use matrix cores better for S5 and cut memory traffic, at the cost of two extra grid barriers per layer and more code complexity.

```diff
diff --git a/kernel.hip b/kernel.hip
--- a/kernel.hip
+++ b/kernel.hip
@@ -18,9 +18,9 @@
     unsigned lo = __builtin_amdgcn_readfirstlane((unsigned)v), hi = __builtin_amdgcn_readfirstlane((unsigned)(v >> 32));
     return ((unsigned long long)hi << 32) | lo;
   }
-  __device__ __forceinline__ const float* in(int i) const { return (const float*)get(i); }
-  __device__ __forceinline__ float* out() const { return (float*)get(35); }
-  __device__ __forceinline__ char* ws() const { return (char*)get(36); }
+  __device__ __forceinline__ const float* in(int i) const { return (const float*)(const __attribute__((address_space(1))) float*)get(i); }
+  __device__ __forceinline__ float* out() const { return (float*)(__attribute__((address_space(1))) float*)get(35); }
+  __device__ __forceinline__ char* ws() const { return (char*)(__attribute__((address_space(1))) char*)get(36); }
 };
 
 constexpr size_t OFF_MOD   = 0;
@@ -29,7 +29,9 @@
 constexpr size_t OFF_GLUT  = OFF_WOUTT + 4194304;
 constexpr size_t OFF_HBF   = OFF_GLUT  + 262144;
 constexpr size_t OFF_Z     = OFF_HBF   + 33554432;
-constexpr size_t OFF_QROT  = OFF_Z     + 117440512;
+constexpr size_t OFF_ZHT   = OFF_Z     + 75497472;
+constexpr size_t OFF_GHT   = OFF_ZHT   + 25165824;
+constexpr size_t OFF_QROT  = OFF_GHT   + 8388608;
 constexpr size_t OFF_VT    = OFF_QROT  + 8388608;
 constexpr size_t OFF_TAPS  = OFF_VT    + 16777216;
 constexpr size_t TAPS_LAYER = 8388608 + 524288;
@@ -48,7 +50,7 @@
 constexpr size_t OFF_CTR   = OFF_BAR   + 16384;
 constexpr size_t WS_TOTAL  = OFF_CTR   + 4096;
 
-constexpr int ZW = 3584;
+constexpr int ZW = 2304, ZQ = 0, ZK = 512, ZS = 1024, ZG = 1280;
 constexpr size_t OUT_K = 16777216, OUT_V = 25165824, OUT_SRE = 33554432, OUT_SIM = 33685504;
 constexpr int LDS_BYTES = 40960;
 #ifndef REP_P0
@@ -57,8 +59,23 @@
 #ifndef REP_GIN
 #define REP_GIN 1
 #endif
-#ifndef REP_MIX
-#define REP_MIX 1
+#ifndef REP_HL
+#define REP_HL 1
+#endif
+#ifndef REP_S5
+#define REP_S5 1
+#endif
+#ifndef REP_AL
+#define REP_AL 1
+#endif
+#ifndef REP_AC
+#define REP_AC 1
+#endif
+#ifndef REP_HC
+#define REP_HC 1
+#endif
+#ifndef REP_GOUT
+#define REP_GOUT 1
 #endif
 
 __device__ __forceinline__ int opq_v(int x) { asm volatile("" : "+v"(x)); return x; }
@@ -154,22 +171,39 @@
 __device__ __forceinline__ void p0_mod(const Params& p, int item, float* lds) {
   const int TIDX = opq_v(threadIdx.x);
   int l = item / 48, n0 = (item % 48) * 64;
-  int col = TIDX & 63, ks = TIDX >> 6;
+  float* sl = lds;
+  float* red = lds + 3072;
   const float* W = p.in(9) + (size_t)l * 1024 * 3072;
   const float* cc = p.in(6);
   const float* cx = p.in(7);
-  float a0 = 0, a1 = 0, a2 = 0;
-  for (int k = ks * 256; k < ks * 256 + 256; ++k) {
-    float w = W[(size_t)k * 3072 + n0 + col];
-    a0 += silu_f(cx[k]) * w; a1 += silu_f(cc[k]) * w; a2 += silu_f(cc[1024 + k]) * w;
-  }
-  lds[(ks * 3 + 0) * 64 + col] = a0; lds[(ks * 3 + 1) * 64 + col] = a1; lds[(ks * 3 + 2) * 64 + col] = a2;
+  for (int e = TIDX; e < 3072; e += 256) { float v = e < 1024 ? cx[e] : cc[e - 1024]; sl[e] = silu_f(v); }
+  __syncthreads();
+  const int cq = TIDX & 15, ks = TIDX >> 4;
+  float acc[3][4];
+#pragma unroll
+  for (int a = 0; a < 3; ++a)
+#pragma unroll
+    for (int b = 0; b < 4; ++b) acc[a][b] = 0.f;
+#pragma unroll 8
+  for (int kk = 0; kk < 64; ++kk) {
+    const int k = ks * 64 + kk;
+    const float4 w = *(const float4*)(W + (size_t)k * 3072 + n0 + cq * 4);
+#pragma unroll
+    for (int a = 0; a < 3; ++a) {
+      const float sv = sl[a * 1024 + k];
+      acc[a][0] += sv * w.x; acc[a][1] += sv * w.y; acc[a][2] += sv * w.z; acc[a][3] += sv * w.w;
+    }
+  }
+#pragma unroll
+  for (int a = 0; a < 3; ++a)
+#pragma unroll
+    for (int b = 0; b < 4; ++b) red[(ks * 3 + a) * 64 + cq * 4 + b] = acc[a][b];
   __syncthreads();
   if (TIDX < 192) {
-    int cnd = TIDX >> 6;
-    float s = 0;
-    for (int q = 0; q < 4; ++q) s += lds[(q * 3 + cnd) * 64 + col];
-    ((float*)(p.ws() + OFF_MOD))[(l * 3 + cnd) * 3072 + n0 + col] = s + p.in(10)[l * 3072 + n0 + col];
+    int cnd = TIDX >> 6, col = TIDX & 63;
+    float sum = 0;
+    for (int q = 0; q < 16; ++q) sum += red[(q * 3 + cnd) * 64 + col];
+    ((float*)(p.ws() + OFF_MOD))[(l * 3 + cnd) * 3072 + n0 + col] = sum + p.in(10)[l * 3072 + n0 + col];
   }
   __syncthreads();
 }
@@ -222,24 +256,29 @@
   float* psum = (float*)(p.ws() + OFF_PSUM + l * PSUM_LAYER) + (lsel ? 0 : 128 * 1024) + chunk * 1024;
   for (int q = 0; q < 4; ++q) {
     int col = q * 256 + TIDX;
-    float w[64];
-#pragma unroll
-    for (int k = 0; k < 64; ++k) w[k] = w3[k * 1024 + col];
     float ad = fabsf(dec[col]);
     bool isb = (col & 256) != 0;
     float asum = 0;
     for (int r8 = 0; r8 < 4; ++r8) {
+      float res[8];
+#pragma unroll
+      for (int rr = 0; rr < 8; ++rr) res[rr] = 0.f;
+#pragma unroll 4
+      for (int k = 0; k < 64; k += 4) {
+        const float wa = w3[k * 1024 + col], wb = w3[(k + 1) * 1024 + col], wc = w3[(k + 2) * 1024 + col], wd = w3[(k + 3) * 1024 + col];
+#pragma unroll
+        for (int rr = 0; rr < 8; ++rr) {
+          const float4 hv = *(const float4*)(h2 + (r8 * 8 + rr) * 64 + k);
+          res[rr] += hv.x * wa + hv.y * wb + hv.z * wc + hv.w * wd;
+        }
+      }
       unsigned pk[4];
 #pragma unroll
       for (int rr = 0; rr < 8; ++rr) {
-        int r = r8 * 8 + rr;
-        float s = 0;
-#pragma unroll
-        for (int k = 0; k < 64; ++k) s += h2[r * 64 + k] * w[k];
-        int ti = t0 + r;
-        s *= __expf(-((float)ti / (float)L) * ad);
-        if (!(isb && ti == 0)) asum += fabsf(s);
-        u16 hb = f2bf(s);
+        int ti = t0 + r8 * 8 + rr;
+        float sv = res[rr] * __expf(-((float)ti / (float)L) * ad);
+        if (!(isb && ti == 0)) asum += fabsf(sv);
+        u16 hb = f2bf(sv);
         if (rr & 1) pk[rr >> 1] |= ((unsigned)hb) << 16; else pk[rr >> 1] = hb;
       }
       u32x4 v = {pk[0], pk[1], pk[2], pk[3]};
@@ -250,7 +289,7 @@
   __syncthreads();
 }
 
-__device__ __forceinline__ void p0_s5(const Params& p, int l, int g, int dir, float* lds) {
+__device__ __forceinline__ void p0_s5(const Params& p, int l, int g, int dir, int part, float* lds) {
   const int TIDX = opq_v(threadIdx.x);
   float2* pw = (float2*)lds;
   float2* bb = pw + 33 * 64;
@@ -284,19 +323,20 @@
   }
   __syncthreads();
   const int lg = l * 16 + g;
-  u16* KK = (u16*)(p.ws() + OFF_S5KK) + ((size_t)lg * 2 + dir) * 8192;
-  for (int e = tid; e < 8192; e += 256) {
+  u16* KK = (u16*)(p.ws() + OFF_S5KK) + (size_t)lg * 2 * 8192;
+  for (int e = part * 2048 + tid; e < part * 2048 + 2048; e += 256) {
     int m = e >> 8, c = (e >> 4) & 15, c2 = e & 15;
+    if (m == 0) continue;
     float s = 0;
     for (int pp = 0; pp < 64; ++pp) {
       float2 C = cm[c * 64 + pp], W = pw[m * 64 + pp], B = bb[pp * 16 + c2];
       float tr = C.x * W.x - C.y * W.y, ti = C.x * W.y + C.y * W.x;
       s += tr * B.x - ti * B.y;
     }
-    KK[e] = f2bf(s);
+    KK[(size_t)(dir == 0 ? 31 + m : 31 - m) * 256 + c * 16 + c2] = f2bf(s);
   }
   u16* E = (u16*)(p.ws() + OFF_S5E) + (size_t)lg * 256 * 512;
-  for (int e = tid; e < 64 * 512; e += 256) {
+  for (int e = part * 8192 + tid; e < part * 8192 + 8192; e += 256) {
     int pp = e >> 9, k = e & 511, j = k >> 4, c2 = k & 15;
     float2 W = pw[(dir == 0 ? 31 - j : j) * 64 + pp], B = bb[pp * 16 + c2];
     float vr = W.x * B.x - W.y * B.y, vi = W.x * B.y + W.y * B.x;
@@ -304,13 +344,44 @@
     E[(size_t)(dir * 128 + 64 + pp) * 512 + k] = f2bf(vi);
   }
   u16* G = (u16*)(p.ws() + OFF_S5G) + (size_t)lg * 512 * 256;
-  for (int e = tid; e < 512 * 64; e += 256) {
+  for (int e = part * 8192 + tid; e < part * 8192 + 8192; e += 256) {
     int row = e >> 6, pp = e & 63, i = row >> 4, c = row & 15;
     float2 C = cm[c * 64 + pp], W = pw[(dir == 0 ? i + 1 : 32 - i) * 64 + pp];
     float tr = C.x * W.x - C.y * W.y, ti = C.x * W.y + C.y * W.x;
     G[(size_t)row * 256 + dir * 128 + pp] = f2bf(tr);
     G[(size_t)row * 256 + dir * 128 + 64 + pp] = f2bf(-ti);
   }
+  __syncthreads();
+}
+
+__device__ __forceinline__ void p0_s5_center(const Params& p, int l, int g, float* lds) {
+  const int TIDX = opq_v(threadIdx.x);
+  float2* qq = (float2*)lds;
+  if (TIDX < 128) {
+    int dir = TIDX >> 6, pp = TIDX & 63;
+    int base = (l * 2 + dir) * 16 + g;
+    float dt = expf(p.in(26)[base]);
+    float ar = p.in(24)[base * 64 + pp], ai = p.in(25)[base * 64 + pp];
+    float mag = expf(ar * dt); float sn, cs; sincosf(ai * dt, &sn, &cs);
+    float nr = mag * cs - 1.f, ni = mag * sn;
+    float den = ar * ar + ai * ai;
+    qq[TIDX] = make_float2((nr * ar + ni * ai) / den, (ni * ar - nr * ai) / den);
+  }
+  __syncthreads();
+  const int c = TIDX >> 4, c2 = TIDX & 15;
+  float s = 0;
+  for (int dir = 0; dir < 2; ++dir) {
+    size_t base = (size_t)((l * 2 + dir) * 16 + g) * 1024;
+    for (int pp = 0; pp < 64; ++pp) {
+      float2 q = qq[dir * 64 + pp];
+      float br = p.in(27)[base + pp * 16 + c2], bi = p.in(28)[base + pp * 16 + c2];
+      float Br = q.x * br - q.y * bi, Bi = q.x * bi + q.y * br;
+      float Cr = p.in(29)[base + c * 64 + pp], Ci = p.in(30)[base + c * 64 + pp];
+      s += Cr * Br - Ci * Bi;
+    }
+  }
+  u16* KK = (u16*)(p.ws() + OFF_S5KK) + (size_t)(l * 16 + g) * 2 * 8192;
+  KK[31 * 256 + c * 16 + c2] = f2bf(s);
   __syncthreads();
 }
 
@@ -331,8 +402,8 @@
 __device__ __forceinline__ void phase0(const Params& p, float* lds) {
   const int TIDX = opq_v(threadIdx.x);
   const int BIDX = opq_s(blockIdx.x);
-  const int N_FILT = 272, N_S5 = 64, N_MOD = 96, N_WIN = 1792, N_WOUT = 512, N_GLU = 32, N_CACHE = 32, N_ROPE = 1;
-  const int total = N_FILT + N_S5 + N_MOD + N_WIN + N_WOUT + N_GLU + N_CACHE + N_ROPE;
+  const int N_FILT = 272, N_S5 = 256, N_MOD = 96, N_WIN = 1792, N_WOUT = 512, N_GLU = 32, N_CACHE = 32, N_S5C = 32, N_ROPE = 1;
+  const int total = N_FILT + N_S5 + N_MOD + N_WIN + N_WOUT + N_GLU + N_CACHE + N_S5C + N_ROPE;
   if (BIDX == 0) { unsigned* bz = (unsigned*)(p.ws() + OFF_BAR); for (int e = TIDX; e < (16384 + 4096) / 4; e += 256) bz[e] = 0u; }
   for (int it = BIDX; it < total; it += gridDim.x) {
     int i = it;
@@ -342,7 +413,7 @@
       continue;
     }
     i -= N_FILT;
-    if (i < N_S5) { p0_s5(p, i >> 5, (i >> 1) & 15, i & 1, lds); continue; }
+    if (i < N_S5) { p0_s5(p, i >> 7, (i >> 3) & 15, (i >> 2) & 1, i & 3, lds); continue; }
     i -= N_S5;
     if (i < N_MOD) { p0_mod(p, i, lds); continue; }
     i -= N_MOD;
@@ -365,6 +436,8 @@
     }
     i -= N_GLU;
     if (i < N_CACHE) { p0_cache(p, i); continue; }
+    i -= N_CACHE;
+    if (i < N_S5C) { p0_s5_center(p, i >> 4, i & 15, lds); continue; }
     float2* tab = (float2*)(p.ws() + OFF_ROPE);
     for (int e = TIDX; e < 1024; e += 256) {
       int pos = e >> 4, k = e & 15;
@@ -426,16 +499,16 @@
   }
 }
 
-template <bool SWAP>
-__device__ __forceinline__ void gemm_mainloop(const u16* __restrict__ A, const u16* __restrict__ Bt, int m0, int n0, char* smem, f32x4 (&acc)[4][4]) {
+template <bool SWAP, class FA, class FB>
+__device__ __forceinline__ void gemm_mainloop_g(FA fa, FB fb, int nk, char* smem, f32x4 (&acc)[4][4]) {
   const int tid = opq_v(threadIdx.x), lane = tid & 63, wid = tid >> 6, wm = wid >> 1, wn = wid & 1, fr = lane & 15, fq = lane >> 4;
   char* sA = smem; char* sB = smem + 16384;
-  for (int kt = 0; kt < 16; ++kt) {
+  for (int kt = 0; kt < nk; ++kt) {
 #pragma unroll
     for (int i = 0; i < 4; ++i) {
       int pch = i * 256 + tid; int r = pch >> 3, cp = pch & 7; int c = cp ^ ((r >> 1) & 7);
-      __builtin_amdgcn_global_load_lds((const unsigned*)(A + (size_t)(m0 + r) * 1024 + kt * 64 + c * 8), (__attribute__((address_space(3))) unsigned*)(sA + pch * 16), 16, 0, 0);
-      __builtin_amdgcn_global_load_lds((const unsigned*)(Bt + (size_t)(n0 + r) * 1024 + kt * 64 + c * 8), (__attribute__((address_space(3))) unsigned*)(sB + pch * 16), 16, 0, 0);
+      __builtin_amdgcn_global_load_lds((const unsigned*)fa(r, kt, c), (__attribute__((address_space(3))) unsigned*)(sA + pch * 16), 16, 0, 0);
+      __builtin_amdgcn_global_load_lds((const unsigned*)fb(r, kt, c), (__attribute__((address_space(3))) unsigned*)(sB + pch * 16), 16, 0, 0);
     }
     __syncthreads();
 #pragma unroll
@@ -457,6 +530,13 @@
     }
     __syncthreads();
   }
+}
+
+template <bool SWAP>
+__device__ __forceinline__ void gemm_mainloop(const u16* __restrict__ A, const u16* __restrict__ Bt, int m0, int n0, char* smem, f32x4 (&acc)[4][4]) {
+  auto fa = [=](int r, int kt, int c) { return A + (size_t)(m0 + r) * 1024 + kt * 64 + c * 8; };
+  auto fb = [=](int r, int kt, int c) { return Bt + (size_t)(n0 + r) * 1024 + kt * 64 + c * 8; };
+  gemm_mainloop_g<SWAP>(fa, fb, 16, smem, acc);
 }
 
 __device__ __forceinline__ void phase_gemm_in(const Params& p, int l, char* smem) {
@@ -477,17 +557,20 @@
 #pragma unroll
       for (int b = 0; b < 4; ++b) acc[a][b] = f32x4{0.f, 0.f, 0.f, 0.f};
     const bool vtile = n0 >= 1792 && n0 < 2304;
-    if (vtile) {
+    const bool ttile = vtile || n0 < 768 || (n0 >= 2560 && n0 < 2816);
+    if (ttile) {
+      u16* tb = vtile ? vT - (size_t)1792 * 16384 : (n0 < 768 ? (u16*)(p.ws() + OFF_ZHT) : (u16*)(p.ws() + OFF_GHT) - (size_t)2560 * 16384);
       gemm_mainloop<false>(A, Bt, m0, n0, smem, acc);
 #pragma unroll
       for (int mt = 0; mt < 4; ++mt)
 #pragma unroll
         for (int nt = 0; nt < 4; ++nt) {
-          int m = m0 + wm * 64 + mt * 16 + fq * 4, n = n0 + wn * 64 + nt * 16 + fr - 1792;
+          int m = m0 + wm * 64 + mt * 16 + fq * 4, n = n0 + wn * 64 + nt * 16 + fr;
           f32x4 v = acc[mt][nt];
           u32x2 o = {pack2(v[0], v[1]), pack2(v[2], v[3])};
-          *reinterpret_cast<u32x2*>(vT + (size_t)n * 16384 + m) = o;
-          if (m0 < 8192) {
+          *reinterpret_cast<u32x2*>(tb + (size_t)n * 16384 + m) = o;
+          n -= 1792;
+          if (vtile && m0 < 8192) {
             int b = m >> 8, t = m & 255, head = n >> 6, d = n & 63;
             float* o2 = p.out() + OUT_V + ((size_t)((b * 2 + l) * 8 + head) * 256 + t) * 64 + d;
             o2[0] = v[0]; o2[64] = v[1]; o2[128] = v[2]; o2[192] = v[3];
@@ -498,6 +581,7 @@
       const int nbase = n0 + wn * 64;
       const bool lat = m0 >= 8192;
       const bool isq = nbase >= 768 && nbase < 1280, isk = nbase >= 1280 && nbase < 1792;
+      const int zbase = nbase < 1792 ? nbase - 768 : nbase - 1280;
 #pragma unroll
       for (int mt = 0; mt < 4; ++mt) {
         int m = m0 + wm * 64 + mt * 16 + fr;
@@ -506,7 +590,7 @@
           for (int nt = 0; nt < 4; ++nt) {
             f32x4 v = acc[mt][nt];
             u32x2 o = {pack2(v[0], v[1]), pack2(v[2], v[3])};
-            *reinterpret_cast<u32x2*>(z + (size_t)m * ZW + nbase + nt * 16 + fq * 4) = o;
+            *reinterpret_cast<u32x2*>(z + (size_t)m * ZW + zbase + nt * 16 + fq * 4) = o;
           }
         }
         if (!lat && isk) {
@@ -526,7 +610,7 @@
             x1 = acc[mt][2][j]; x2 = acc[mt][3][j];
             r[2][j] = x1 * b.x - x2 * b.y; r[3][j] = x2 * b.x + x1 * b.y;
           }
-          u16* dst = isq ? qrot + (size_t)(m - 8192) * 512 + (nbase - 768) + fq * 4 : z + (size_t)m * ZW + nbase + fq * 4;
+          u16* dst = isq ? qrot + (size_t)(m - 8192) * 512 + (nbase - 768) + fq * 4 : z + (size_t)m * ZW + zbase + fq * 4;
 #pragma unroll
           for (int nt = 0; nt < 4; ++nt) {
             u32x2 o = {pack2(r[nt][0], r[nt][1]), pack2(r[nt][2], r[nt][3])};
@@ -570,8 +654,34 @@
 }
 
 struct AttState { float m, l; f32x16 o0, o1; };
-
-__device__ __forceinline__ void attn_tile(const f32x16& s, AttState& st, const u16* vt, size_t vstride, int lane) {
+struct KFrag { bf16x8 k[4]; };
+struct VFrag { u32x2 v[8]; };
+
+__device__ __forceinline__ void load_k(KFrag& f, const u16* kp) {
+#pragma unroll
+  for (int ks = 0; ks < 4; ++ks) f.k[ks] = ld16(kp + ks * 16);
+}
+__device__ __forceinline__ void load_v(VFrag& f, const u16* vt, size_t vstride, int lane) {
+  const int d = lane & 31, h = lane >> 5;
+#pragma unroll
+  for (int dt = 0; dt < 2; ++dt)
+#pragma unroll
+    for (int sp = 0; sp < 2; ++sp) {
+      const u16* v0 = vt + (size_t)(dt * 32 + d) * vstride + 16 * sp + 4 * h;
+      f.v[(dt * 2 + sp) * 2] = *reinterpret_cast<const u32x2*>(v0);
+      f.v[(dt * 2 + sp) * 2 + 1] = *reinterpret_cast<const u32x2*>(v0 + 8);
+    }
+}
+__device__ __forceinline__ f32x16 qk_tile(const KFrag& kf, const bf16x8 (&qf)[4]) {
+  f32x16 s;
+#pragma unroll
+  for (int i = 0; i < 16; ++i) s[i] = 0.f;
+#pragma unroll
+  for (int ks = 0; ks < 4; ++ks) s = mfma32(kf.k[ks], qf[ks], s);
+  return s;
+}
+
+__device__ __forceinline__ void attn_tile(const f32x16& s, AttState& st, const VFrag& vf) {
   float mx = s[0];
 #pragma unroll
   for (int i = 1; i < 16; ++i) mx = fmaxf(mx, s[i]);
@@ -584,18 +694,13 @@
   st.l = st.l * alpha + ps; st.m = mn;
 #pragma unroll
   for (int i = 0; i < 16; ++i) { st.o0[i] *= alpha; st.o1[i] *= alpha; }
-  const int d = lane & 31, h = lane >> 5;
 #pragma unroll
   for (int sp = 0; sp < 2; ++sp) {
     u32x4 pw = {pack2(pv[8 * sp], pv[8 * sp + 1]), pack2(pv[8 * sp + 2], pv[8 * sp + 3]), pack2(pv[8 * sp + 4], pv[8 * sp + 5]), pack2(pv[8 * sp + 6], pv[8 * sp + 7])};
     bf16x8 pf = __builtin_bit_cast(bf16x8, pw);
-    const u16* v0 = vt + (size_t)d * vstride + 16 * sp + 4 * h;
-    u32x2 a0 = *reinterpret_cast<const u32x2*>(v0), a1 = *reinterpret_cast<const u32x2*>(v0 + 8);
-    u32x4 va = {a0[0], a0[1], a1[0], a1[1]};
+    u32x4 va = {vf.v[sp * 2][0], vf.v[sp * 2][1], vf.v[sp * 2 + 1][0], vf.v[sp * 2 + 1][1]};
     st.o0 = mfma32(__builtin_bit_cast(bf16x8, va), pf, st.o0);
-    const u16* v1 = v0 + 32 * vstride;
-    u32x2 b0 = *reinterpret_cast<const u32x2*>(v1), b1 = *reinterpret_cast<const u32x2*>(v1 + 8);
-    u32x4 vb = {b0[0], b0[1], b1[0], b1[1]};
+    u32x4 vb = {vf.v[(2 + sp) * 2][0], vf.v[(2 + sp) * 2][1], vf.v[(2 + sp) * 2 + 1][0], vf.v[(2 + sp) * 2 + 1][1]};
     st.o1 = mfma32(__builtin_bit_cast(bf16x8, vb), pf, st.o1);
   }
 }
@@ -604,16 +709,19 @@
   float lt = st.l + __shfl_xor(st.l, 32);
   float inv = 1.f / lt;
   const int h = lane >> 5;
+  u32x2 gg[8];
+#pragma unroll
+  for (int q = 0; q < 8; ++q) gg[q] = *reinterpret_cast<const u32x2*>(z + (size_t)tok * ZW + ZG + 256 + head * 64 + (q >> 2) * 32 + 8 * (q & 3) + 4 * h);
 #pragma unroll
   for (int dt = 0; dt < 2; ++dt)
 #pragma unroll
     for (int rg = 0; rg < 4; ++rg) {
       int d0 = dt * 32 + 8 * rg + 4 * h;
-      u32x2 gg = *reinterpret_cast<const u32x2*>(z + (size_t)tok * ZW + 2560 + 256 + head * 64 + d0);
+      u32x2 g2 = gg[dt * 4 + rg];
       float o[4];
 #pragma unroll
       for (int i = 0; i < 4; ++i) o[i] = (dt ? st.o1[4 * rg + i] : st.o0[4 * rg + i]) * inv;
-      o[0] *= silu_f(bfl(gg[0])); o[1] *= silu_f(bfh(gg[0])); o[2] *= silu_f(bfl(gg[1])); o[3] *= silu_f(bfh(gg[1]));
+      o[0] *= silu_f(bfl(g2[0])); o[1] *= silu_f(bfh(g2[0])); o[2] *= silu_f(bfl(g2[1])); o[3] *= silu_f(bfh(g2[1]));
       u32x2 ov = {pack2(o[0], o[1]), pack2(o[2], o[3])};
       *reinterpret_cast<u32x2*>(ybf + (size_t)tok * 1024 + 256 + head * 64 + d0) = ov;
     }
@@ -627,31 +735,37 @@
   u16* ybf = (u16*)(p.ws() + OFF_HBF);
   const int lane = TIDX & 63, wid = TIDX >> 6, r = lane & 31, h = lane >> 5;
   const int tok0 = b * 256;
+  const u16* kbase = z + (size_t)(tok0 + r) * ZW + ZK + head * 64 + 8 * h;
+  const u16* vbase = vT + (size_t)(head * 64) * 16384 + tok0;
+#pragma unroll 1
   for (int pass = 0; pass < 2; ++pass) {
     const int qt = wid + 4 * pass;
     const int qtok = tok0 + qt * 32 + r;
     bf16x8 qf[4];
 #pragma unroll
-    for (int ks = 0; ks < 4; ++ks) qf[ks] = ld16(z + (size_t)qtok * ZW + 768 + head * 64 + ks * 16 + 8 * h);
+    for (int ks = 0; ks < 4; ++ks) qf[ks] = ld16(z + (size_t)qtok * ZW + ZQ + head * 64 + ks * 16 + 8 * h);
     AttState st; st.m = -1e30f; st.l = 0.f;
 #pragma unroll
     for (int i = 0; i < 16; ++i) { st.o0[i] = 0.f; st.o1[i] = 0.f; }
+    KFrag kc, kn; VFrag vf;
+    load_k(kc, kbase);
+#pragma unroll 1
     for (int kt = 0; kt < 8; ++kt) {
-      f32x16 s;
-#pragma unroll
-      for (int i = 0; i < 16; ++i) s[i] = 0.f;
-      const u16* kp = z + (size_t)(tok0 + kt * 32 + r) * ZW + 1280 + head * 64 + 8 * h;
-#pragma unroll
-      for (int ks = 0; ks < 4; ++ks) s = mfma32(ld16(kp + ks * 16), qf[ks], s);
+      load_v(vf, vbase + kt * 32, 16384, lane);
+      load_k(kn, kbase + (size_t)((kt + 1) & 7) * 32 * ZW);
+      __builtin_amdgcn_sched_barrier(0);
+      f32x16 s = qk_tile(kc, qf);
 #pragma unroll
       for (int i = 0; i < 16; ++i) s[i] *= 0.125f;
-      attn_tile(s, st, vT + (size_t)(head * 64) * 16384 + tok0 + kt * 32, 16384, lane);
+      attn_tile(s, st, vf);
+      kc = kn;
+      __builtin_amdgcn_sched_barrier(0);
     }
     attn_finish(st, z, ybf, qtok, head, lane);
   }
 }
 
-__device__ __forceinline__ void attn_lat_item(const Params& p, int l, int item) {
+__device__ __forceinline__ void attn_lat_item(const Params& p, int l, int item, char* smem) {
   const int TIDX = opq_v(threadIdx.x);
   const int b = item >> 8, head = (item >> 5) & 7, rp = item & 31;
   const u16* z = (const u16*)(p.ws() + OFF_Z);
@@ -659,6 +773,12 @@
   const u16* qrot = (const u16*)(p.ws() + OFF_QROT);
   u16* ybf = (u16*)(p.ws() + OFF_HBF);
   const int lane = TIDX & 63, wid = TIDX >> 6, r = lane & 31, h = lane >> 5;
+  float* rpl = (float*)smem;
+  {
+    const float* rpb = p.in(23) + (size_t)(l * 8 + head) * 15 * 31;
+    for (int e = TIDX; e < 465; e += 256) rpl[e] = rpb[e];
+    __syncthreads();
+  }
   const int grow = rp * 2 + (wid >> 1), qt = wid & 1;
   const int qc = qt * 32 + r;
   const int ltok = b * 4096 + grow * 64 + qc;
@@ -666,61 +786,64 @@
   AttState st; st.m = -1e30f; st.l = 0.f;
 #pragma unroll
   for (int i = 0; i < 16; ++i) { st.o0[i] = 0.f; st.o1[i] = 0.f; }
+  KFrag kc, kn; VFrag vf;
+  int rs = grow - 4; rs = rs < 0 ? 0 : (rs > 56 ? 56 : rs);
+  const u16* kwin = z + (size_t)(8192 + b * 4096 + rs * 64 + r) * ZW + ZK + head * 64 + 8 * h;
+  const u16* vwin = vT + (size_t)(head * 64) * 16384 + 8192 + b * 4096 + rs * 64;
   {
     bf16x8 qf[4];
 #pragma unroll
-    for (int ks = 0; ks < 4; ++ks) qf[ks] = ld16(z + (size_t)qtok * ZW + 768 + head * 64 + ks * 16 + 8 * h);
-    const u16* ck = (const u16*)(p.ws() + OFF_CKB) + (size_t)((l * 2 + b) * 8 + head) * 16384;
+    for (int ks = 0; ks < 4; ++ks) qf[ks] = ld16(z + (size_t)qtok * ZW + ZQ + head * 64 + ks * 16 + 8 * h);
+    const u16* ck = (const u16*)(p.ws() + OFF_CKB) + (size_t)((l * 2 + b) * 8 + head) * 16384 + (size_t)r * 64 + 8 * h;
     const u16* cv = (const u16*)(p.ws() + OFF_CVT) + (size_t)((l * 2 + b) * 8 + head) * 16384;
+    load_k(kc, ck);
+#pragma unroll 1
     for (int kt = 0; kt < 8; ++kt) {
-      f32x16 s;
-#pragma unroll
-      for (int i = 0; i < 16; ++i) s[i] = 0.f;
-      const u16* kp = ck + (size_t)(kt * 32 + r) * 64 + 8 * h;
-#pragma unroll
-      for (int ks = 0; ks < 4; ++ks) s = mfma32(ld16(kp + ks * 16), qf[ks], s);
+      load_v(vf, cv + kt * 32, 256, lane);
+      if (kt < 7) load_k(kn, ck + (size_t)(kt + 1) * 32 * 64); else load_k(kn, kwin);
+      __builtin_amdgcn_sched_barrier(0);
+      f32x16 s = qk_tile(kc, qf);
 #pragma unroll
       for (int i = 0; i < 16; ++i) s[i] *= 0.125f;
-      attn_tile(s, st, cv + kt * 32, 256, lane);
+      attn_tile(s, st, vf);
+      kc = kn;
+      __builtin_amdgcn_sched_barrier(0);
     }
   }
   {
     bf16x8 qf[4];
 #pragma unroll
     for (int ks = 0; ks < 4; ++ks) qf[ks] = ld16(qrot + (size_t)ltok * 512 + head * 64 + ks * 16 + 8 * h);
-    const float* rpb = p.in(23) + (size_t)(l * 8 + head) * 15 * 31;
-    int rs = grow - 4; rs = rs < 0 ? 0 : (rs > 56 ? 56 : rs);
     int cstart = qc - 8; cstart = cstart < 0 ? 0 : (cstart > 48 ? 48 : cstart);
-    for (int wi = 0; wi < 8; ++wi) {
-      const int kr = rs + wi;
-      const float* rb = rpb + (kr - grow + 7) * 31;
-      for (int hf = 0; hf < 2; ++hf) {
-        const int ktok = 8192 + b * 4096 + kr * 64 + hf * 32;
-        f32x16 s;
-#pragma unroll
-        for (int i = 0; i < 16; ++i) s[i] = 0.f;
-        const u16* kp = z + (size_t)(ktok + r) * ZW + 1280 + head * 64 + 8 * h;
-#pragma unroll
-        for (int ks = 0; ks < 4; ++ks) s = mfma32(ld16(kp + ks * 16), qf[ks], s);
-#pragma unroll
-        for (int i = 0; i < 16; ++i) {
-          int kc = hf * 32 + (i & 3) + 8 * (i >> 2) + 4 * h;
-          bool valid = kc >= cstart && kc < cstart + 16;
-          int ci = kc - qc + 15; ci = ci < 0 ? 0 : (ci > 30 ? 30 : ci);
-          float bias = rb[ci];
-          s[i] = valid ? s[i] * 0.125f + bias : -INFINITY;
-        }
-        attn_tile(s, st, vT + (size_t)(head * 64) * 16384 + ktok, 16384, lane);
-      }
+#pragma unroll 1
+    for (int t = 0; t < 16; ++t) {
+      const int wi = t >> 1, hf = t & 1;
+      load_v(vf, vwin + t * 32, 16384, lane);
+      load_k(kn, kwin + (size_t)((t + 1) & 15) * 32 * ZW);
+      __builtin_amdgcn_sched_barrier(0);
+      f32x16 s = qk_tile(kc, qf);
+      const float* rb = rpl + (rs + wi - grow + 7) * 31;
+#pragma unroll
+      for (int i = 0; i < 16; ++i) {
+        int kcol = hf * 32 + (i & 3) + 8 * (i >> 2) + 4 * h;
+        bool valid = kcol >= cstart && kcol < cstart + 16;
+        int ci = kcol - qc + 15; ci = ci < 0 ? 0 : (ci > 30 ? 30 : ci);
+        float bias = rb[ci];
+        s[i] = valid ? s[i] * 0.125f + bias : -INFINITY;
+      }
+      attn_tile(s, st, vf);
+      kc = kn;
+      __builtin_amdgcn_sched_barrier(0);
     }
   }
   attn_finish(st, z, ybf, qtok, head, lane);
+  __syncthreads();
 }
 
 __device__ __forceinline__ float hy_zc(const u16* zcol, int t, int L, float w0, float w1, float w2, float bias) {
-  float a = bias + w1 * bf2f(zcol[(size_t)t * ZW]);
-  if (t > 0) a += w0 * bf2f(zcol[(size_t)(t - 1) * ZW]);
-  if (t < L - 1) a += w2 * bf2f(zcol[(size_t)(t + 1) * ZW]);
+  float a = bias + w1 * bf2f(zcol[t]);
+  if (t > 0) a += w0 * bf2f(zcol[t - 1]);
+  if (t < L - 1) a += w2 * bf2f(zcol[t + 1]);
   return a;
 }
 
@@ -729,7 +852,8 @@
   u16* Hs = (u16*)smem;
   u16* UR = (u16*)(smem + 18432);
   float* red = (float*)(smem + 18432 + 16960);
-  const u16* z = (const u16*)(p.ws() + OFF_Z);
+  const u16* zhT = (const u16*)(p.ws() + OFF_ZHT);
+  const u16* ghT = (const u16*)(p.ws() + OFF_GHT);
   u16* ybf = (u16*)(p.ws() + OFF_HBF);
   const u16* taps = (const u16*)(p.ws() + OFF_TAPS + l * TAPS_LAYER);
   const float* psum = (const float*)(p.ws() + OFF_PSUM + l * PSUM_LAYER);
@@ -742,12 +866,25 @@
     if (lane == 0) red[wid] = s;
   }
   {
-    float w0 = cw[ch], w1 = cw[768 + ch], w2 = cw[1536 + ch], bs = cb[ch];
-    for (int e = tid; e < 2 * 4240; e += 256) {
-      int b = e / 4240, i = e % 4240; int t = 4159 - i;
-      float v = 0.f;
-      if (t >= 0 && t < 4096) v = hy_zc(z + (size_t)(8192 + b * 4096) * ZW + ch, t, 4096, w0, w1, w2, bs);
-      UR[e] = f2bf(v);
+    const float w0 = cw[ch], w1 = cw[768 + ch], w2 = cw[1536 + ch], bs = cb[ch];
+    for (int cidx = tid; cidx < 2 * 530; cidx += 256) {
+      const int b = cidx >= 530 ? 1 : 0, ci = cidx - b * 530;
+      const int i0 = ci * 8, tlo = 4152 - i0;
+      const u16* zr = zhT + (size_t)ch * 16384 + 8192 + b * 4096;
+      u32x4 ov = {0u, 0u, 0u, 0u};
+      if (tlo >= 0 && tlo <= 4088) {
+        const u32x4 raw = *reinterpret_cast<const u32x4*>(zr + tlo);
+        float zc[10];
+        zc[0] = tlo > 0 ? bf2f(zr[tlo - 1]) : 0.f;
+        zc[9] = tlo < 4088 ? bf2f(zr[tlo + 8]) : 0.f;
+#pragma unroll
+        for (int k = 0; k < 4; ++k) { zc[1 + 2 * k] = bfl(raw[k]); zc[2 + 2 * k] = bfh(raw[k]); }
+        float vals[8];
+#pragma unroll
+        for (int k = 0; k < 8; ++k) vals[k] = bs + w0 * zc[k] + w1 * zc[k + 1] + w2 * zc[k + 2];
+        ov = u32x4{pack2(vals[7], vals[6]), pack2(vals[5], vals[4]), pack2(vals[3], vals[2]), pack2(vals[1], vals[0])};
+      }
+      *reinterpret_cast<u32x4*>(UR + b * 4240 + i0) = ov;
     }
   }
   __syncthreads();
@@ -758,10 +895,24 @@
     const float inv = 1.f / (red[o * 2] + red[o * 2 + 1]);
     const u16* tf = taps + (size_t)(o * 512 + ch) * 4096;
     const u16* tb = taps + (size_t)(o * 512 + 256 + ch) * 4096;
-    for (int i = tid; i < 8192; i += 256) {
-      float v = 0.f;
-      if (i >= 4096) v = bf2f(tf[i - 4096]); else if (i > 0) v = bf2f(tb[4096 - i]);
-      Hs[i + 8 * (i >> 6)] = f2bf(v * inv);
+    for (int ci = tid; ci < 1024; ci += 256) {
+      const int i0 = ci * 8;
+      float v[8];
+      if (i0 >= 4096) {
+        const u32x4 raw = *reinterpret_cast<const u32x4*>(tf + i0 - 4096);
+#pragma unroll
+        for (int k = 0; k < 4; ++k) { v[2 * k] = bfl(raw[k]); v[2 * k + 1] = bfh(raw[k]); }
+      } else {
+        const u32x4 raw = *reinterpret_cast<const u32x4*>(tb + 4088 - i0);
+        float A[8];
+#pragma unroll
+        for (int k = 0; k < 4; ++k) { A[2 * k] = bfl(raw[k]); A[2 * k + 1] = bfh(raw[k]); }
+        v[0] = i0 > 0 ? bf2f(tb[4096 - i0]) : 0.f;
+#pragma unroll
+        for (int k = 1; k < 8; ++k) v[k] = A[8 - k];
+      }
+      u32x4 ov = {pack2(v[0] * inv, v[1] * inv), pack2(v[2] * inv, v[3] * inv), pack2(v[4] * inv, v[5] * inv), pack2(v[6] * inv, v[7] * inv)};
+      *reinterpret_cast<u32x4*>(Hs + i0 + 8 * (i0 >> 6)) = ov;
     }
     __syncthreads();
     f32x16 acc0, acc1;
@@ -787,11 +938,11 @@
     const int gcol = o == 0 ? 256 + ch : 512 + ch;
     const float w0 = cw[gcol], w1 = cw[768 + gcol], w2 = cw[1536 + gcol], bs = cb[gcol];
     const float hb = p.in(22)[(l * 2 + o) * 256 + ch];
-    const u16* zg = z + (size_t)(8192 + bsel * 4096) * ZW + gcol;
-#pragma unroll
-    for (int i0 = 0; i0 < 32; i0 += 4) {
-#pragma unroll
-      for (int ii = 0; ii < 4; ++ii) {
+    const u16* zg = zhT + (size_t)gcol * 16384 + 8192 + bsel * 4096;
+#pragma unroll
+    for (int i0 = 0; i0 < 32; i0 += 8) {
+#pragma unroll
+      for (int ii = 0; ii < 8; ++ii) {
         const int i = i0 + ii;
         int row = (i & 3) + 8 * ((i & 15) >> 2) + 4 * g + 32 * (i >> 4);
         int t = 64 * row + c;
@@ -802,7 +953,7 @@
         float rv = xg * (conv + hb * uv);
         if (o == 1) {
           size_t tok = 8192 + bsel * 4096 + t;
-          float gv = bf2f(z[tok * ZW + 2560 + ch]);
+          float gv = bf2f(ghT[(size_t)ch * 16384 + tok]);
           ybf[tok * 1024 + ch] = f2bf(rv * silu_f(gv));
         }
         if (i < 16) acc0[i & 15] = rv; else acc1[i & 15] = rv;
@@ -829,17 +980,18 @@
   const int ch = cg4 * 4 + wid;
   float* Hs = (float*)smem + wid * 1024;
   float* U = Hs + 512;
-  const u16* z = (const u16*)(p.ws() + OFF_Z);
+  const u16* zhT = (const u16*)(p.ws() + OFF_ZHT);
+  const u16* ghT = (const u16*)(p.ws() + OFF_GHT);
   u16* ybf = (u16*)(p.ws() + OFF_HBF);
   const u16* taps = (const u16*)(p.ws() + OFF_TAPS + l * TAPS_LAYER + 8388608);
   const float* psum = (const float*)(p.ws() + OFF_PSUM + l * PSUM_LAYER) + 128 * 1024;
   const float* cw = p.in(13) + l * 3 * 768; const float* cb = p.in(14) + l * 768;
-  const u16* zs = z + (size_t)(b * 256) * ZW;
+  const u16* zs = zhT + b * 256;
   float vv[4];
   {
     float w0 = cw[ch], w1 = cw[768 + ch], w2 = cw[1536 + ch], bs = cb[ch];
 #pragma unroll
-    for (int i = 0; i < 4; ++i) { int t = lane + 64 * i; vv[i] = hy_zc(zs + ch, t, 256, w0, w1, w2, bs); U[t] = vv[i]; }
+    for (int i = 0; i < 4; ++i) { int t = lane + 64 * i; vv[i] = hy_zc(zs + (size_t)ch * 16384, t, 256, w0, w1, w2, bs); U[t] = vv[i]; }
   }
   for (int o = 0; o < 2; ++o) {
     float s = 0.f;
@@ -867,7 +1019,7 @@
 #pragma unroll
     for (int i = 0; i < 4; ++i) {
       int t = lane + 64 * i;
-      float xg = hy_zc(zs + gcol, t, 256, w0, w1, w2, bs);
+      float xg = hy_zc(zs + (size_t)gcol * 16384, t, 256, w0, w1, w2, bs);
       res[i] = xg * (acc[i] + hb * vv[i]);
     }
     __syncthreads();
@@ -878,7 +1030,7 @@
 #pragma unroll
       for (int i = 0; i < 4; ++i) {
         size_t tok = b * 256 + lane + 64 * i;
-        float gv = bf2f(z[tok * ZW + 2560 + ch]);
+        float gv = bf2f(ghT[(size_t)ch * 16384 + tok]);
         ybf[tok * 1024 + ch] = f2bf(res[i] * silu_f(gv));
       }
     }
@@ -886,156 +1038,133 @@
   }
 }
 
-__device__ __forceinline__ int s5_tokbase(int ss, int col) {
-  if (ss < 2) return 8192 + ss * 4096 + 32 * col;
-  return (16 * (ss - 2) + (col >> 3)) * 256 + 32 * (col & 7);
-}
-
-__device__ __forceinline__ void s5_item(const Params& p, int l, int item) {
-  const int TIDX = opq_v(threadIdx.x);
-  const int g = item >> 2, ss = item & 3;
+__device__ __forceinline__ int s5_tokbase(int col) {
+  if (col < 256) return 8192 + (col >> 7) * 4096 + 32 * (col & 127);
+  return ((col - 256) >> 3) * 256 + 32 * (col & 7);
+}
+
+__device__ __forceinline__ void s5_gemm1_tile(const Params& p, int l, int tile, char* smem) {
+  const int TIDX = opq_v(threadIdx.x);
+  const int g = tile >> 3, m0 = ((tile >> 1) & 3) * 128, n0 = (tile & 1) * 128;
   const int lg = l * 16 + g;
   const u16* z = (const u16*)(p.ws() + OFF_Z);
   const u16* E = (const u16*)(p.ws() + OFF_S5E) + (size_t)lg * 256 * 512;
-  const u16* G = (const u16*)(p.ws() + OFF_S5G) + (size_t)lg * 512 * 256;
-  const u16* KK = (const u16*)(p.ws() + OFF_S5KK) + (size_t)lg * 2 * 8192;
-  float* Eu = (float*)(p.ws() + OFF_EU) + (size_t)item * 256 * 128;
-  u16* Sin = (u16*)(p.ws() + OFF_SIN) + (size_t)item * 128 * 256;
-  u16* yg = (u16*)(p.ws() + OFF_YG);
-  const int tid = TIDX, lane = tid & 63, wid = tid >> 6, r = lane & 31, h = lane >> 5;
-  const int col = wid * 32 + r;
-  const int tb = s5_tokbase(ss, col);
-  const u16* ub = z + (size_t)tb * ZW + 2304 + g * 16 + 8 * h;
-  for (int half = 0; half < 2; ++half) {
-    f32x16 acc[4];
-#pragma unroll
-    for (int a = 0; a < 4; ++a)
-#pragma unroll
-      for (int i = 0; i < 16; ++i) acc[a][i] = 0.f;
-    for (int j = 0; j < 32; ++j) {
-      bf16x8 uf = ld16(ub + (size_t)j * ZW);
-#pragma unroll
-      for (int rt = 0; rt < 4; ++rt) {
-        bf16x8 ef = ld16(E + (size_t)(half * 128 + rt * 32 + r) * 512 + j * 16 + 8 * h);
-        acc[rt] = mfma32(ef, uf, acc[rt]);
-      }
-    }
-#pragma unroll
-    for (int rt = 0; rt < 4; ++rt)
-#pragma unroll
-      for (int i = 0; i < 16; ++i) {
-        int row = half * 128 + rt * 32 + (i & 3) + 8 * (i >> 2) + 4 * h;
-        Eu[row * 128 + col] = acc[rt][i];
-      }
-  }
-  __syncthreads();
-  if (ss < 2) {
-    if (tid < 128) {
-      int dir = tid >> 6, pp = tid & 63;
-      int base = (l * 2 + dir) * 16 + g;
-      float dt = expf(p.in(26)[base]);
-      float ar = p.in(24)[base * 64 + pp], ai = p.in(25)[base * 64 + pp];
-      float mag = expf(ar * dt * 32.f);
-      double tw = (double)(ai * dt) * 32.0 * 0.15915494309189535; tw -= floor(tw);
-      float sn, cs; sincosf((float)(tw * 6.283185307179586), &sn, &cs);
-      float lr = mag * cs, li = mag * sn;
-      size_t sidx = ((size_t)((ss * 2 + l) * 2 + dir) * 16 + g) * 64 + pp;
-      float sr = p.in(4)[sidx], si = p.in(5)[sidx];
-      const float* er = Eu + (dir * 128 + pp) * 128; const float* ei = er + 64 * 128;
-#pragma unroll 4
-      for (int c4 = 0; c4 < 32; ++c4) {
-        const int cb = dir == 0 ? c4 * 4 : 124 - c4 * 4;
-        const float4 vr = *(const float4*)(er + cb), vi = *(const float4*)(ei + cb);
-        const float rr[4] = {vr.x, vr.y, vr.z, vr.w}, ii[4] = {vi.x, vi.y, vi.z, vi.w};
-#pragma unroll
-        for (int q = 0; q < 4; ++q) {
-          const int k = dir == 0 ? q : 3 - q;
-          const int c2 = cb + k;
-          Sin[c2 * 256 + dir * 128 + pp] = f2bf(sr); Sin[c2 * 256 + dir * 128 + 64 + pp] = f2bf(si);
-          const float er_ = dir == 0 ? rr[q] : rr[3 - q], ei_ = dir == 0 ? ii[q] : ii[3 - q];
-          float nr = lr * sr - li * si + er_, ni = lr * si + li * sr + ei_;
-          sr = nr; si = ni;
-        }
-      }
-    }
-  } else {
-    for (int e = tid; e < 2048; e += 256) {
-      int sq = e >> 7, dir = (e >> 6) & 1, pp = e & 63;
-      int base = (l * 2 + dir) * 16 + g;
-      float dt = expf(p.in(26)[base]);
-      float ar = p.in(24)[base * 64 + pp], ai = p.in(25)[base * 64 + pp];
-      float mag = expf(ar * dt * 32.f);
-      double tw = (double)(ai * dt) * 32.0 * 0.15915494309189535; tw -= floor(tw);
-      float sn, cs; sincosf((float)(tw * 6.283185307179586), &sn, &cs);
-      float lr = mag * cs, li = mag * sn;
-      float sr = 0.f, si = 0.f;
-      const float* er = Eu + (dir * 128 + pp) * 128; const float* ei = er + 64 * 128;
-      for (int cc = 0; cc < 8; ++cc) {
-        int c2 = sq * 8 + (dir == 0 ? cc : 7 - cc);
-        Sin[c2 * 256 + dir * 128 + pp] = f2bf(sr); Sin[c2 * 256 + dir * 128 + 64 + pp] = f2bf(si);
-        float nr = lr * sr - li * si + er[c2], ni = lr * si + li * sr + ei[c2];
+  float* Eu = (float*)(p.ws() + OFF_EU) + (size_t)g * 512 * 256;
+  f32x4 acc[4][4];
+#pragma unroll
+  for (int a = 0; a < 4; ++a)
+#pragma unroll
+    for (int b = 0; b < 4; ++b) acc[a][b] = f32x4{0.f, 0.f, 0.f, 0.f};
+  auto fa = [=](int r, int kt, int c) { int k = kt * 64 + c * 8; return z + (size_t)(s5_tokbase(m0 + r) + (k >> 4)) * ZW + ZS + g * 16 + (k & 8); };
+  auto fb = [=](int r, int kt, int c) { return E + (size_t)(n0 + r) * 512 + kt * 64 + c * 8; };
+  gemm_mainloop_g<true>(fa, fb, 8, smem, acc);
+  const int lane = TIDX & 63, wid = TIDX >> 6, wm = wid >> 1, wn = wid & 1, fr = lane & 15, fq = lane >> 4;
+#pragma unroll
+  for (int mt = 0; mt < 4; ++mt)
+#pragma unroll
+    for (int nt = 0; nt < 4; ++nt) {
+      int m = m0 + wm * 64 + mt * 16 + fr, n = n0 + wn * 64 + nt * 16 + fq * 4;
+      f32x4 v = acc[mt][nt];
+      *(float4*)(Eu + (size_t)m * 256 + n) = make_float4(v[0], v[1], v[2], v[3]);
+    }
+}
+
+__device__ __forceinline__ void s5_scan_item(const Params& p, int l, int item) {
+  const int TIDX = opq_v(threadIdx.x);
+  const int g = item >> 2, part = item & 3;
+  const float* Eu = (const float*)(p.ws() + OFF_EU) + (size_t)g * 512 * 256;
+  u16* Sin = (u16*)(p.ws() + OFF_SIN) + (size_t)g * 512 * 256;
+  const int tid = TIDX;
+  const int nchain = part < 2 ? 128 : 2048;
+  for (int e = tid; e < nchain; e += 256) {
+    const int sq = e >> 7, dir = (e >> 6) & 1, pp = e & 63;
+    const int base = (l * 2 + dir) * 16 + g;
+    float dt = expf(p.in(26)[base]);
+    float ar = p.in(24)[base * 64 + pp], ai = p.in(25)[base * 64 + pp];
+    float mag = expf(ar * dt * 32.f);
+    double tw = (double)(ai * dt) * 32.0 * 0.15915494309189535; tw -= floor(tw);
+    float sn, cs; sincosf((float)(tw * 6.283185307179586), &sn, &cs);
+    const float lr = mag * cs, li = mag * sn;
+    float sr = 0.f, si = 0.f;
+    int col0, nch;
+    if (part < 2) {
+      size_t sidx = ((size_t)((part * 2 + l) * 2 + dir) * 16 + g) * 64 + pp;
+      sr = p.in(4)[sidx]; si = p.in(5)[sidx];
+      col0 = part * 128; nch = 128;
+    } else { col0 = 256 + (16 * (part - 2) + sq) * 8; nch = 8; }
+    const int rrow = dir * 128 + pp;
+    for (int c8 = 0; c8 < nch; c8 += 8) {
+      float er[8], ei[8];
+#pragma unroll
+      for (int q = 0; q < 8; ++q) {
+        const int cc = c8 + q; const int c2 = col0 + (dir == 0 ? cc : nch - 1 - cc);
+        er[q] = Eu[(size_t)c2 * 256 + rrow]; ei[q] = Eu[(size_t)c2 * 256 + rrow + 64];
+      }
+      __builtin_amdgcn_sched_barrier(0);
+#pragma unroll
+      for (int q = 0; q < 8; ++q) {
+        const int cc = c8 + q; const int c2 = col0 + (dir == 0 ? cc : nch - 1 - cc);
+        Sin[(size_t)c2 * 256 + rrow] = f2bf(sr); Sin[(size_t)c2 * 256 + rrow + 64] = f2bf(si);
+        float nr = lr * sr - li * si + er[q], ni = lr * si + li * sr + ei[q];
         sr = nr; si = ni;
       }
-      int bq = 16 * (ss - 2) + sq;
+    }
+    if (part >= 2) {
+      int bq = 16 * (part - 2) + sq;
       size_t oidx = ((size_t)((bq * 2 + l) * 2 + dir) * 16 + g) * 64 + pp;
       p.out()[OUT_SRE + oidx] = sr; p.out()[OUT_SIM + oidx] = si;
     }
   }
-  __syncthreads();
+}
+
+__device__ __forceinline__ void s5_gemm3_tile(const Params& p, int l, int tile, char* smem) {
+  const int TIDX = opq_v(threadIdx.x);
+  const int g = tile >> 4, m0 = ((tile >> 2) & 3) * 128, n0 = (tile & 3) * 128;
+  const int lg = l * 16 + g;
+  const u16* z = (const u16*)(p.ws() + OFF_Z);
+  const u16* G = (const u16*)(p.ws() + OFF_S5G) + (size_t)lg * 512 * 256;
+  const u16* KKc = (const u16*)(p.ws() + OFF_S5KK) + (size_t)lg * 2 * 8192;
+  const u16* Sin = (const u16*)(p.ws() + OFF_SIN) + (size_t)g * 512 * 256;
+  u16* yg = (u16*)(p.ws() + OFF_YG);
+  f32x4 acc[4][4];
+#pragma unroll
+  for (int a = 0; a < 4; ++a)
+#pragma unroll
+    for (int b = 0; b < 4; ++b) acc[a][b] = f32x4{0.f, 0.f, 0.f, 0.f};
+  auto fa = [=](int r, int kt, int c) {
+    if (kt < 8) { int k = kt * 64 + c * 8; return z + (size_t)(s5_tokbase(m0 + r) + (k >> 4)) * ZW + ZS + g * 16 + (k & 8); }
+    return Sin + (size_t)(m0 + r) * 256 + (kt - 8) * 64 + c * 8;
+  };
+  auto fb = [=](int r, int kt, int c) {
+    const int n = n0 + r;
+    if (kt < 8) { int k = kt * 64 + c * 8; int j = k >> 4; return KKc + (size_t)((n >> 4) - j + 31) * 256 + (n & 15) * 16 + (k & 8); }
+    return G + (size_t)n * 256 + (kt - 8) * 64 + c * 8;
+  };
+  gemm_mainloop_g<true>(fa, fb, 12, smem, acc);
+  const int lane = TIDX & 63, wid = TIDX >> 6, wm = wid >> 1, wn = wid & 1, fr = lane & 15, fq = lane >> 4;
   const float* dsk = p.in(31) + l * 256 + g * 16;
-  for (int rg = 0; rg < 4; ++rg) {
-    f32x16 acc[4];
-#pragma unroll
-    for (int a = 0; a < 4; ++a)
-#pragma unroll
-      for (int i = 0; i < 16; ++i) acc[a][i] = 0.f;
-    for (int j = 0; j < 32; ++j) {
-      bf16x8 uf = ld16(ub + (size_t)j * ZW);
-#pragma unroll
-      for (int rt = 0; rt < 4; ++rt) {
-        int i = 2 * (rg * 4 + rt) + (r >> 4), c = r & 15;
-        int m = i - j;
-        if (j <= 2 * (rg * 4 + rt) + 1) {
-          bf16x8 f = zero8();
-          if (m >= 0) f = ld16(KK + (size_t)m * 256 + c * 16 + 8 * h);
-          acc[rt] = mfma32(f, uf, acc[rt]);
-        }
-        if (j >= 2 * (rg * 4 + rt)) {
-          bf16x8 f = zero8();
-          if (m <= 0) f = ld16(KK + 8192 + (size_t)(-m) * 256 + c * 16 + 8 * h);
-          acc[rt] = mfma32(f, uf, acc[rt]);
-        }
-      }
-    }
-    for (int ks = 0; ks < 16; ++ks) {
-      bf16x8 sf = ld16(Sin + (size_t)col * 256 + ks * 16 + 8 * h);
-#pragma unroll
-      for (int rt = 0; rt < 4; ++rt) {
-        bf16x8 gf = ld16(G + (size_t)((rg * 4 + rt) * 32 + r) * 256 + ks * 16 + 8 * h);
-        acc[rt] = mfma32(gf, sf, acc[rt]);
-      }
-    }
-#pragma unroll
-    for (int rt = 0; rt < 4; ++rt)
-#pragma unroll
-      for (int q = 0; q < 4; ++q) {
-        int i = 2 * (rg * 4 + rt) + (q >> 1);
-        int c0 = 8 * (q & 1) + 4 * h;
-        size_t tok = tb + i;
-        u32x2 uu = *reinterpret_cast<const u32x2*>(z + tok * ZW + 2304 + g * 16 + c0);
-        float uvals[4] = {bfl(uu[0]), bfh(uu[0]), bfl(uu[1]), bfh(uu[1])};
-        float o[4];
-#pragma unroll
-        for (int e = 0; e < 4; ++e) {
-          float y = acc[rt][4 * q + e] + dsk[c0 + e] * uvals[e];
-          float t3 = 0.7978845608028654f * (y + 0.044715f * y * y * y);
-          o[e] = 0.5f * y * (1.f + tanhf(t3));
-        }
-        u32x2 ov = {pack2(o[0], o[1]), pack2(o[2], o[3])};
-        *reinterpret_cast<u32x2*>(yg + tok * 256 + g * 16 + c0) = ov;
-      }
-  }
-  __syncthreads();
+#pragma unroll
+  for (int mt = 0; mt < 4; ++mt) {
+    const int col = m0 + wm * 64 + mt * 16 + fr;
+    const int tb = s5_tokbase(col);
+#pragma unroll
+    for (int nt = 0; nt < 4; ++nt) {
+      const int n = n0 + wn * 64 + nt * 16 + fq * 4;
+      const int i = n >> 4, c0 = n & 15;
+      const size_t tok = tb + i;
+      u32x2 uu = *reinterpret_cast<const u32x2*>(z + tok * ZW + ZS + g * 16 + c0);
+      float uvals[4] = {bfl(uu[0]), bfh(uu[0]), bfl(uu[1]), bfh(uu[1])};
+      float o[4];
+#pragma unroll
+      for (int e = 0; e < 4; ++e) {
+        float y = acc[mt][nt][e] + dsk[c0 + e] * uvals[e];
+        float t3 = 0.7978845608028654f * (y + 0.044715f * y * y * y);
+        o[e] = 0.5f * y * (1.f + tanhf(t3));
+      }
+      u32x2 ov = {pack2(o[0], o[1]), pack2(o[2], o[3])};
+      *reinterpret_cast<u32x2*>(yg + tok * 256 + g * 16 + c0) = ov;
+    }
+  }
 }
 
 __device__ __forceinline__ void glu_item(const Params& p, int l, int item) {
@@ -1066,7 +1195,7 @@
     for (int q = 0; q < 4; ++q) {
       int n0 = wid * 64 + rt * 32 + 8 * q + 4 * h;
       u32x2 yy = *reinterpret_cast<const u32x2*>(yg + (size_t)tok * 256 + n0);
-      u32x2 gg = *reinterpret_cast<const u32x2*>(z + (size_t)tok * ZW + 2560 + 768 + n0);
+      u32x2 gg = *reinterpret_cast<const u32x2*>(z + (size_t)tok * ZW + ZG + 768 + n0);
       float yv[4] = {bfl(yy[0]), bfh(yy[0]), bfl(yy[1]), bfh(yy[1])};
       float gv[4] = {bfl(gg[0]), bfh(gg[0]), bfl(gg[1]), bfh(gg[1])};
       float o[4];
@@ -1080,26 +1209,34 @@
     }
 }
 
+template <int SUB>
 __device__ __forceinline__ void phase_mixers(const Params& p, int l, char* smem) {
-  const int N_HL = 256, N_S5 = 64, N_AL = 512, N_AC = 256, N_HC = 2048;
-  const int total = N_HL + N_S5 + N_AL + N_AC + N_HC;
-  unsigned* ctr = (unsigned*)(p.ws() + OFF_CTR) + 64 * l;
+  const int NA = SUB == 0 ? 256 * REP_HL : (SUB == 1 ? 64 * REP_S5 : 256 * REP_S5);
+  const int NB = SUB == 0 ? 128 * REP_S5 : (SUB == 1 ? 512 * REP_AL : 256 * REP_AC);
+  const int NC = SUB == 2 ? 2048 * REP_HC : 0;
+  const int total = NA + NB + NC;
+  unsigned* ctr = (unsigned*)(p.ws() + OFF_CTR) + 64 * (l * 3 + SUB);
   for (;;) {
     int i = next_item(ctr, smem);
     if (i >= total) break;
-    if (i < N_HL) { hyena_lat_item(p, l, i, smem); continue; }
-    i -= N_HL;
-    if (i < N_S5) { s5_item(p, l, i); continue; }
-    i -= N_S5;
-    if (i < N_AL) { attn_lat_item(p, l, i); continue; }
-    i -= N_AL;
-    if (i < N_AC) { attn_ctx_item(p, i); continue; }
-    i -= N_AC;
-    hyena_ctx_item(p, l, i, smem);
-  }
-}
-
-__global__ void __launch_bounds__(256, 2) fwd_megakernel(KArgs ka) {
+    const int lq = opq_s(l);
+    Params q; q.tab = (const unsigned long long*)(smem + opq_s(LDS_BYTES));
+    if (SUB == 0) {
+      if (i < NA) { hyena_lat_item(q, lq, i % 256, smem); continue; }
+      s5_gemm1_tile(q, lq, (i - NA) % 128, smem);
+    } else if (SUB == 1) {
+      if (i < NA) { s5_scan_item(q, lq, i % 64); continue; }
+      attn_lat_item(q, lq, (i - NA) % 512, smem);
+    } else {
+      if (i < NA) { s5_gemm3_tile(q, lq, i % 256, smem); continue; }
+      i -= NA;
+      if (i < NB) { attn_ctx_item(q, i % 256); continue; }
+      hyena_ctx_item(q, lq, (i - NB) % 2048, smem);
+    }
+  }
+}
+
+__global__ void __launch_bounds__(256, 2) __attribute__((amdgpu_waves_per_eu(2, 2))) fwd_megakernel(KArgs ka) {
   __shared__ __attribute__((aligned(16))) char smem[LDS_BYTES + 512];
   cg::grid_group grid = cg::this_grid();
   {
@@ -1112,6 +1249,7 @@
     __syncthreads();
   }
   Params p; p.tab = (const unsigned long long*)(smem + LDS_BYTES);
+  for (int rep = 1; rep < REP_P0; ++rep) { phase0(p, (float*)smem); grid.sync(); }
   phase0(p, (float*)smem);
   grid.sync();
   volatile LAS unsigned* xst = (volatile LAS unsigned*)(smem + LDS_BYTES + 480);
@@ -1123,12 +1261,18 @@
     const int l = opq_s(l0);
     phase_prenorm(p, l);
     xcd_barrier(xb);
+    for (int rep = 1; rep < REP_GIN; ++rep) { phase_gemm_in(p, l, smem); xcd_barrier(xb); }
     phase_gemm_in(p, l, smem);
     xcd_barrier(xb);
-    phase_mixers(p, l, smem);
+    phase_mixers<0>(p, l, smem);
+    xcd_barrier(xb);
+    phase_mixers<1>(p, l, smem);
+    xcd_barrier(xb);
+    phase_mixers<2>(p, l, smem);
     xcd_barrier(xb);
     for (int it = blockIdx.x; it < 512; it += gridDim.x) glu_item(p, l, it);
     xcd_barrier(xb);
+    for (int rep = 1; rep < REP_GOUT; ++rep) { if (l == 0) { phase_gemm_out(p, l, smem); xcd_barrier(xb); } }
     phase_gemm_out(p, l, smem);
     xcd_barrier(xb);
   }
```

Result: faster. 1.695 ms (-12.5%).
